# Optimization experiments

Hardware: AMD Instinct MI355X
Metric: run time of the kernel (lower is better)

Reference implementation:

```python
"""Hybrid parallel-head-group backbone (2 layers) for a flow-matching / diffusion generator over latent tokens.

Inputs:
  x     (BATCH, SEQ, D_MODEL)      noisy latent tokens on a grid of width GRID_W (row = t // GRID_W, col = t % GRID_W)
  c     (BATCH, D_MODEL)           per-sample conditioning vector (timestep + pooled condition)
  ctx   (BATCH, CTX_LEN, D_MODEL)  context tokens, an un-noised prefix passing through the same layer weights
  c_ctx (D_MODEL,)                 learned constant conditioning vector for context tokens
  per-layer parameters stacked on a leading DEPTH axis.
Output:
  (BATCH, SEQ, D_MODEL) latent stream after DEPTH layers.

Each layer: adaLN-modulated pre-RMSNorm -> one combined input projection whose columns are split into three
head groups (GQA attention with QK-norm and 2-D axial rotary, multi-scale centred pooling mixer, 2-D Fourier mixer)
-> concatenation -> one output projection -> gated residual; then adaLN-modulated pre-RMSNorm -> SwiGLU FFN -> gated residual.
Context tokens use c_ctx for modulation and only read context tokens; latent queries attend to latent + context keys
in one softmax; pooling / Fourier treat context and latent as separate sequences.
"""
import jax, jax.numpy as jnp
from jax import lax

D_MODEL = 1024
BATCH = 16
SEQ = 4096
DEPTH = 2

GRID_W = 64
CTX_LEN = 256
HEAD_DIM = 64
ATTN_WIDTH = D_MODEL // 2
N_Q_HEADS = ATTN_WIDTH // HEAD_DIM
N_KV_HEADS = N_Q_HEADS // 4
GQA_GROUP = N_Q_HEADS // N_KV_HEADS
KV_WIDTH = N_KV_HEADS * HEAD_DIM
POOL_WINDOWS = (2, 4, 8, 16)
N_POOL_GROUPS = len(POOL_WINDOWS)
POOL_WIDTH = D_MODEL // 4
POOL_GROUP = POOL_WIDTH // N_POOL_GROUPS
N_FOURIER_GROUPS = 4
FOURIER_WIDTH = D_MODEL // 4
FOURIER_GROUP = FOURIER_WIDTH // N_FOURIER_GROUPS
MIX_WIDTH = ATTN_WIDTH + POOL_WIDTH + FOURIER_WIDTH
Q_END = ATTN_WIDTH
K_END = Q_END + KV_WIDTH
KV_END = K_END + KV_WIDTH
POOL_END = KV_END + POOL_WIDTH
IN_WIDTH = POOL_END + FOURIER_WIDTH
D_FF = -(-8 * D_MODEL // (3 * 256)) * 256
Q_BLOCK = 128
ROPE_THETA = 10000.0
EPS = 1e-6


def rms_norm(x, g):
    xf = x.astype(jnp.float32)
    y = xf * lax.rsqrt(jnp.mean(xf * xf, axis=-1, keepdims=True) + EPS)
    return (y * g.astype(jnp.float32)).astype(x.dtype)


def axial_rope_tables(length):
    rows = length // GRID_W
    row_ids = jnp.repeat(jnp.arange(rows), GRID_W).astype(jnp.float32)
    col_ids = jnp.tile(jnp.arange(GRID_W), rows).astype(jnp.float32)
    n_freq = HEAD_DIM // 4
    freqs = ROPE_THETA ** (-jnp.arange(n_freq, dtype=jnp.float32) / n_freq)
    ang = jnp.stack([row_ids[:, None] * freqs, col_ids[:, None] * freqs], axis=1)
    return jnp.cos(ang), jnp.sin(ang)


def apply_rope(x, cos, sin):
    n_freq = HEAD_DIM // 4
    xf = x.astype(jnp.float32).reshape(*x.shape[:-1], 2, 2, n_freq)
    x1, x2 = xf[..., 0, :], xf[..., 1, :]
    cb, sb = cos[None, :, None], sin[None, :, None]
    out = jnp.stack([x1 * cb - x2 * sb, x2 * cb + x1 * sb], axis=-2)
    return out.reshape(x.shape).astype(x.dtype)


def gqa_softmax(qg, k, v):
    s = jnp.einsum('bqgrd,bkgd->bgrqk', qg, k, preferred_element_type=jnp.float32) * (HEAD_DIM ** -0.5)
    p = jax.nn.softmax(s, axis=-1).astype(v.dtype)
    return jnp.einsum('bgrqk,bkgd->bqgrd', p, v)


def latent_attention(q, k, v, k_ctx, v_ctx):
    b, s = q.shape[:2]
    n_blk = s // Q_BLOCK
    k_all = jnp.concatenate([k_ctx, k], axis=1)
    v_all = jnp.concatenate([v_ctx, v], axis=1)
    qb = q.reshape(b, n_blk, Q_BLOCK, N_KV_HEADS, GQA_GROUP, HEAD_DIM).transpose(1, 0, 2, 3, 4, 5)
    o = lax.map(lambda qblk: gqa_softmax(qblk, k_all, v_all), qb)
    return o.transpose(1, 0, 2, 3, 4, 5).reshape(b, s, ATTN_WIDTH)


def context_attention(q, k, v):
    b, cl = q.shape[:2]
    qg = q.reshape(b, cl, N_KV_HEADS, GQA_GROUP, HEAD_DIM)
    return gqa_softmax(qg, k, v).reshape(b, cl, ATTN_WIDTH)


def pool_mix(u, w_pool, pool_scale):
    b, length, _ = u.shape
    ug = u.astype(jnp.float32).reshape(b, length, N_POOL_GROUPS, POOL_GROUP)
    cs = jnp.concatenate([jnp.zeros((b, 1, N_POOL_GROUPS, POOL_GROUP), jnp.float32),
                          jnp.cumsum(ug, axis=1)], axis=1)
    t = jnp.arange(length)
    means = []
    for gi, w in enumerate(POOL_WINDOWS):
        lo = jnp.clip(t - w // 2, 0, length)
        hi = jnp.clip(t + w - w // 2, 0, length)
        cs_g = cs[:, :, gi]
        cnt = (hi - lo).astype(jnp.float32)
        means.append((cs_g[:, hi] - cs_g[:, lo]) / cnt[None, :, None])
    d = jnp.stack(means, axis=2) - ug
    y = jnp.einsum('blgc,gcd->blgd', d, w_pool.astype(jnp.float32)).reshape(b, length, POOL_WIDTH)
    return (y * pool_scale.astype(jnp.float32)).astype(u.dtype)


def fourier_mix(u, w_four):
    b, length, _ = u.shape
    ug = u.astype(jnp.float32).reshape(b, length, N_FOURIER_GROUPS, FOURIER_GROUP)
    f = jnp.fft.fft2(ug, axes=(1, 3), norm='ortho').real
    y = jnp.einsum('blgc,gcd->blgd', f, w_four.astype(jnp.float32))
    return y.reshape(b, length, FOURIER_WIDTH).astype(u.dtype)


def head_rms(x, g):
    return rms_norm(x, g)


def swiglu(h, w_gate_up, w_down):
    gate, up = jnp.split(h @ w_gate_up, 2, axis=-1)
    return (jax.nn.silu(gate) * up) @ w_down


def setup_inputs(seed: int = 0) -> dict:
    key = jax.random.key(seed)
    ks = jax.random.split(key, 18)
    f32 = jnp.float32

    def nrm(k, shape, s):
        return jax.random.normal(k, shape, f32) * s

    return {
        "x": nrm(ks[0], (BATCH, SEQ, D_MODEL), 1.0),
        "c": nrm(ks[1], (BATCH, D_MODEL), 1.0),
        "ctx": nrm(ks[2], (BATCH, CTX_LEN, D_MODEL), 1.0),
        "c_ctx": nrm(ks[3], (D_MODEL,), 1.0),
        "w_ada": nrm(ks[4], (DEPTH, D_MODEL, 6 * D_MODEL), D_MODEL ** -0.5),
        "b_ada": nrm(ks[5], (DEPTH, 6 * D_MODEL), 0.01),
        "g_mix": 1.0 + nrm(ks[6], (DEPTH, D_MODEL), 0.02),
        "g_ffn": 1.0 + nrm(ks[7], (DEPTH, D_MODEL), 0.02),
        "w_in": nrm(ks[8], (DEPTH, D_MODEL, IN_WIDTH), D_MODEL ** -0.5),
        "q_gain": 1.0 + nrm(ks[9], (DEPTH, HEAD_DIM), 0.02),
        "k_gain": 1.0 + nrm(ks[10], (DEPTH, HEAD_DIM), 0.02),
        "w_pool": nrm(ks[11], (DEPTH, N_POOL_GROUPS, POOL_GROUP, POOL_GROUP), POOL_GROUP ** -0.5),
        "pool_scale": 1.0 + nrm(ks[12], (DEPTH, POOL_WIDTH), 0.02),
        "w_four": nrm(ks[13], (DEPTH, N_FOURIER_GROUPS, FOURIER_GROUP, FOURIER_GROUP), FOURIER_GROUP ** -0.5),
        "w_out": nrm(ks[14], (DEPTH, MIX_WIDTH, D_MODEL), MIX_WIDTH ** -0.5),
        "w_gate_up": nrm(ks[15], (DEPTH, D_MODEL, 2 * D_FF), D_MODEL ** -0.5),
        "w_down": nrm(ks[16], (DEPTH, D_FF, D_MODEL), D_FF ** -0.5),
    }


def reference(x, c, ctx, c_ctx, w_ada, b_ada, g_mix, g_ffn, w_in, q_gain, k_gain,
              w_pool, pool_scale, w_four, w_out, w_gate_up, w_down):
    b, s, _ = x.shape
    cl = ctx.shape[1]
    cos, sin = axial_rope_tables(s)
    sc, scc = jax.nn.silu(c), jax.nn.silu(c_ctx)
    for i in range(DEPTH):
        update_ctx = i < DEPTH - 1
        mod_x = (sc @ w_ada[i] + b_ada[i])[:, None, :]
        mod_c = scc @ w_ada[i] + b_ada[i]
        sh1, sc1, ga1, sh2, sc2, ga2 = jnp.split(mod_x, 6, axis=-1)
        csh1, csc1, cga1, csh2, csc2, cga2 = jnp.split(mod_c, 6, axis=-1)

        hx = rms_norm(x, g_mix[i]) * (1.0 + sc1) + sh1
        hc = rms_norm(ctx, g_mix[i]) * (1.0 + csc1) + csh1
        zx = hx @ w_in[i]
        if update_ctx:
            zc = hc @ w_in[i]
            zc_kv = zc[..., Q_END:KV_END]
        else:
            zc_kv = hc @ w_in[i][:, Q_END:KV_END]
        kc = head_rms(zc_kv[..., :KV_WIDTH].reshape(b, cl, N_KV_HEADS, HEAD_DIM), k_gain[i])
        vc = zc_kv[..., KV_WIDTH:].reshape(b, cl, N_KV_HEADS, HEAD_DIM)

        q = apply_rope(head_rms(zx[..., :Q_END].reshape(b, s, N_Q_HEADS, HEAD_DIM), q_gain[i]), cos, sin)
        k = apply_rope(head_rms(zx[..., Q_END:K_END].reshape(b, s, N_KV_HEADS, HEAD_DIM), k_gain[i]), cos, sin)
        v = zx[..., K_END:KV_END].reshape(b, s, N_KV_HEADS, HEAD_DIM)
        mx = jnp.concatenate([
            latent_attention(q, k, v, kc, vc),
            pool_mix(zx[..., KV_END:POOL_END], w_pool[i], pool_scale[i]),
            fourier_mix(zx[..., POOL_END:], w_four[i]),
        ], axis=-1)
        x = x + ga1 * (mx @ w_out[i])

        if update_ctx:
            qc = head_rms(zc[..., :Q_END].reshape(b, cl, N_Q_HEADS, HEAD_DIM), q_gain[i])
            mc = jnp.concatenate([
                context_attention(qc, kc, vc),
                pool_mix(zc[..., KV_END:POOL_END], w_pool[i], pool_scale[i]),
                fourier_mix(zc[..., POOL_END:], w_four[i]),
            ], axis=-1)
            ctx = ctx + cga1 * (mc @ w_out[i])

        fx = rms_norm(x, g_ffn[i]) * (1.0 + sc2) + sh2
        x = x + ga2 * swiglu(fx, w_gate_up[i], w_down[i])
        if update_ctx:
            fc = rms_norm(ctx, g_ffn[i]) * (1.0 + csc2) + csh2
            ctx = ctx + cga2 * swiglu(fc, w_gate_up[i], w_down[i])
    return x
```

## Files before the change

kernel.hip:

```cpp
#include <hip/hip_runtime.h>
#include <hip/hip_bf16.h>
#include <hip/hip_cooperative_groups.h>
#include <cstdio>
#include <cstdint>
#include <cmath>
namespace pg8 {
#define PG8_LAS __attribute__((address_space(3)))
typedef unsigned short bf16_t;
typedef short bf16x8 __attribute__((ext_vector_type(8)));
typedef float f32x4 __attribute__((ext_vector_type(4)));
typedef unsigned u32x4 __attribute__((ext_vector_type(4)));
constexpr int BM = 256, BK = 64, HALF = 128, HTB = HALF * BK * 2  , STAGE_BYTES = 8 * HTB, NXCD = 8, WGM = 8;

__host__ __device__ __forceinline__ int lds_byte(int r, int c) { const int st = (r >> 4) * 2 + (c >> 5), rr = r & 15, cc = c & 31, ob = rr * 64 + cc * 2; return st * 1024 + (ob ^ (((ob >> 9) & 1) << 5)); }
__host__ __device__ __forceinline__ void stage_rc(int b, int& R, int& C) { const int st = b / 1024, sb = b % 1024, swz = sb ^ (((sb >> 9) & 1) << 5); R = (st >> 1) * 16 + swz / 64; C = (st & 1) * 32 + (swz % 64) / 2; }
__host__ __device__ __forceinline__ int perm32(int rho) { const int n = rho >> 4, i = rho & 15; return 8 * (i >> 2) + 4 * n + (i & 3); }

struct Unit { int pm, pn; };
struct Gemm { const bf16_t* A; const bf16_t* Bt; int M, N, K; };

struct StaticOrder {
    int nM, nN, nwg, G, c;
    __host__ __device__ void init(int M, int N, int G_, int c_) { nM = M / BM; nN = N / BM; nwg = nM * nN; G = G_; c = c_; }
    __host__ __device__ bool next(int i, Unit& u) const {
        const long L = (long)i * G + c; if (L >= nwg) return false;
        int wgid = (int)L; { const int q = nwg / NXCD, r = nwg % NXCD, xcd = wgid % NXCD, off = wgid / NXCD; wgid = (xcd < r ? xcd * (q + 1) : r * (q + 1) + (xcd - r) * q) + off; }
        const int nig = WGM * nN, gid = wgid / nig, fm = gid * WGM, gsz = (nM - fm) < WGM ? (nM - fm) : WGM;
        u.pm = fm + ((wgid % nig) % gsz); u.pn = (wgid % nig) / gsz; return true;
    }
    __device__ __forceinline__ void a_ready(const Unit&) const {}
    __device__ __forceinline__ void done(const Unit&) const {}
};

__device__ __forceinline__ unsigned cvt_pk_bf16(float lo, float hi) { unsigned r; asm volatile("v_cvt_pk_bf16_f32 %0, %1, %2" : "=v"(r) : "v"(lo), "v"(hi)); return r; }
typedef float f32x2 __attribute__((ext_vector_type(2)));
constexpr int XROWS = 65536, CTXL = 256, SEQL = 4096, MODW = 6144;
struct EpiIn {
    static constexpr bool PERM = true, AFTER_DRAIN = false;
    bf16_t* Z; bf16_t* PQt; bf16_t* PQtc; int row_off, col_off;
    bf16_t* QP; bf16_t* KP; bf16_t* VP; const float* qg; const float* kg; const PG8_LAS float* rope; float qscale;
    __device__ __forceinline__ void operator()(const f32x4 (&acc)[2][2][4][2], const Unit& u, int wr, int wc, int fr, int fq) const {
        const int gr0 = row_off + u.pm * BM, ct = (col_off >> 8) + u.pn;
        if (ct < 3) {
            const bool isx = gr0 < XROWS, isv = (ct == 2) && (wc >= 2), isq = ct < 2;
            f32x4 gn[2][2];
            { const float* gp = (isq ? qg : kg) + 8 * fq;
#pragma unroll
              for (int bj = 0; bj < 2; ++bj)
#pragma unroll
                  for (int n = 0; n < 2; ++n) gn[bj][n] = *(const f32x4*)(gp + 32 * bj + 4 * n); }
            const float osc = isq ? qscale : 1.0f;
            const int half = fq >> 1, f0 = 8 * (fq & 1);
#pragma unroll
            for (int ai = 0; ai < 2; ++ai)
#pragma unroll
                for (int m = 0; m < 4; ++m) {
                    const int grow = gr0 + ai * HALF + wr * 64 + m * 16 + fr;
                    const int b = isx ? (grow >> 12) : ((grow - XROWS) >> 8), t = isx ? (grow & 4095) : ((grow - XROWS) & 255);
                    const size_t kvrow = (size_t)b * (SEQL + CTXL) + (isx ? CTXL + t : t);
                    if (isv) {
#pragma unroll
                        for (int bj = 0; bj < 2; ++bj) { const f32x4 v0 = acc[ai][bj][m][0], v1 = acc[ai][bj][m][1];
                            u32x4 w; w.x = cvt_pk_bf16(v0[0], v0[1]); w.y = cvt_pk_bf16(v0[2], v0[3]); w.z = cvt_pk_bf16(v1[0], v1[1]); w.w = cvt_pk_bf16(v1[2], v1[3]);
                            *(u32x4*)(VP + kvrow * 128 + (wc - 2) * 64 + 32 * bj + 8 * fq) = w; }
                    } else {
                        float ss = 0.f;
#pragma unroll
                        for (int bj = 0; bj < 2; ++bj)
#pragma unroll
                            for (int n = 0; n < 2; ++n) { const f32x4 v = acc[ai][bj][m][n]; ss += (v[0] * v[0] + v[1] * v[1]) + (v[2] * v[2] + v[3] * v[3]); }
                        ss += __shfl_xor(ss, 16); ss += __shfl_xor(ss, 32);
                        const float rstd = 1.0f / sqrtf(ss * (1.0f / 64.0f) + 1e-6f);
#pragma unroll
                        for (int bj = 0; bj < 2; ++bj) { f32x4 y[2];
#pragma unroll
                            for (int n = 0; n < 2; ++n) y[n] = acc[ai][bj][m][n] * rstd * gn[bj][n];
                            f32x4 pr[2];
#pragma unroll
                            for (int n = 0; n < 2; ++n)
#pragma unroll
                                for (int j = 0; j < 4; ++j) pr[n][j] = __shfl_xor(y[n][j], 32);
                            if (isx) { const int pos = bj == 0 ? (t >> 6) : (t & 63); const PG8_LAS float* cp = rope + pos * 16 + f0;
#pragma unroll
                                for (int n = 0; n < 2; ++n) { const f32x4 c = *(const PG8_LAS f32x4*)(cp + 4 * n), s = *(const PG8_LAS f32x4*)(cp + 1024 + 4 * n);
                                    y[n] = half == 0 ? y[n] * c - pr[n] * s : y[n] * c + pr[n] * s; } }
                            const f32x4 o0 = y[0] * osc, o1 = y[1] * osc;
                            u32x4 w; w.x = cvt_pk_bf16(o0[0], o0[1]); w.y = cvt_pk_bf16(o0[2], o0[3]); w.z = cvt_pk_bf16(o1[0], o1[1]); w.w = cvt_pk_bf16(o1[2], o1[3]);
                            bf16_t* dst = isq ? QP + (size_t)grow * 512 + (ct * 4 + wc) * 64 + 32 * bj + 8 * fq : KP + kvrow * 128 + wc * 64 + 32 * bj + 8 * fq;
                            *(u32x4*)dst = w; }
                    }
                }
        } else if (ct == 3) {
            bf16_t* base = Z + (size_t)(gr0 + wr * 64 + fr) * 1024 + ct * 256 + wc * 32 + 8 * fq;
#pragma unroll
            for (int ai = 0; ai < 2; ++ai)
#pragma unroll
                for (int m = 0; m < 4; ++m) { bf16_t* rowp = base + (size_t)(ai * HALF + m * 16) * 1024;
#pragma unroll
                    for (int bj = 0; bj < 2; ++bj) { const f32x4 v0 = acc[ai][bj][m][0], v1 = acc[ai][bj][m][1];
                        u32x4 w; w.x = cvt_pk_bf16(v0[0], v0[1]); w.y = cvt_pk_bf16(v0[2], v0[3]); w.z = cvt_pk_bf16(v1[0], v1[1]); w.w = cvt_pk_bf16(v1[2], v1[3]);
                        *(u32x4*)(rowp + bj * HALF) = w; } }
        } else {
            const int part = ct - 4; const bool isx = gr0 < XROWS;
            const int b = isx ? (gr0 >> 12) : ((gr0 - XROWS) >> 8);
            const int L = isx ? SEQL : CTXL;
            const int l0 = (isx ? (gr0 & 4095) : 0) + wr * 64 + fr;
            bf16_t* T = isx ? PQt : PQtc;
#pragma unroll
            for (int bj = 0; bj < 2; ++bj)
#pragma unroll
                for (int n = 0; n < 2; ++n)
#pragma unroll
                    for (int j = 0; j < 4; ++j) { const int cc = bj * HALF + wc * 32 + 8 * fq + 4 * n + j;
                        bf16_t* cp = T + ((size_t)((b * 256 + cc) * 2 + part)) * L + l0;
#pragma unroll
                        for (int ai = 0; ai < 2; ++ai)
#pragma unroll
                            for (int m = 0; m < 4; ++m) cp[ai * HALF + m * 16] = (bf16_t)(cvt_pk_bf16(acc[ai][bj][m][n][j], 0.f) & 0xffffu); }
        }
    }
};
struct EpiRes {
    static constexpr bool PERM = true, AFTER_DRAIN = false;
    const float* bx; const float* bc; const bf16_t* bs; bf16_t* os; float* of; const float* gate;
    __device__ __forceinline__ void operator()(const f32x4 (&acc)[2][2][4][2], const Unit& u, int wr, int wc, int fr, int fq) const {
        const bool isx = u.pm < 256;
        const float* gt = gate + (size_t)(isx ? (u.pm >> 4) : 16) * MODW;
        const int col0 = u.pn * BM + wc * 32 + 8 * fq;
        f32x4 gv[2][2];
#pragma unroll
        for (int bj = 0; bj < 2; ++bj)
#pragma unroll
            for (int n = 0; n < 2; ++n) gv[bj][n] = *(const f32x4*)(gt + col0 + bj * HALF + 4 * n);
        const bool bf32 = bx != nullptr, obf = os != nullptr;
#pragma unroll
        for (int ai = 0; ai < 2; ++ai)
#pragma unroll
            for (int m = 0; m < 4; ++m) { const size_t grow = (size_t)u.pm * BM + ai * HALF + wr * 64 + m * 16 + fr;
#pragma unroll
                for (int bj = 0; bj < 2; ++bj) { const size_t off = grow * 1024 + col0 + bj * HALF; f32x4 b0, b1;
                    if (bf32) { const float* bp = isx ? bx + off : bc + (off - (size_t)XROWS * 1024); b0 = *(const f32x4*)bp; b1 = *(const f32x4*)(bp + 4); }
                    else { const u32x4 w = *(const u32x4*)(bs + off);
                        b0 = (f32x4){__builtin_bit_cast(float, w.x << 16), __builtin_bit_cast(float, w.x & 0xffff0000u), __builtin_bit_cast(float, w.y << 16), __builtin_bit_cast(float, w.y & 0xffff0000u)};
                        b1 = (f32x4){__builtin_bit_cast(float, w.z << 16), __builtin_bit_cast(float, w.z & 0xffff0000u), __builtin_bit_cast(float, w.w << 16), __builtin_bit_cast(float, w.w & 0xffff0000u)}; }
                    const f32x4 o0 = b0 + gv[bj][0] * acc[ai][bj][m][0], o1 = b1 + gv[bj][1] * acc[ai][bj][m][1];
                    if (obf) { u32x4 w; w.x = cvt_pk_bf16(o0[0], o0[1]); w.y = cvt_pk_bf16(o0[2], o0[3]); w.z = cvt_pk_bf16(o1[0], o1[1]); w.w = cvt_pk_bf16(o1[2], o1[3]); *(u32x4*)(os + off) = w; }
                    else { *(f32x4*)(of + off) = o0; *(f32x4*)(of + off + 4) = o1; } } }
    }
};
struct EpiSwiglu {
    static constexpr bool PERM = true, AFTER_DRAIN = false;
    bf16_t* H;
    __device__ __forceinline__ void operator()(const f32x4 (&acc)[2][2][4][2], const Unit& u, int wr, int wc, int fr, int fq) const {
        bf16_t* base = H + (size_t)(u.pm * BM + wr * 64 + fr) * 2816 + u.pn * HALF + wc * 32 + 8 * fq;
#pragma unroll
        for (int ai = 0; ai < 2; ++ai)
#pragma unroll
            for (int m = 0; m < 4; ++m) { float r[8];
#pragma unroll
                for (int n = 0; n < 2; ++n)
#pragma unroll
                    for (int j = 0; j < 4; ++j) { const float g = acc[ai][0][m][n][j], up = acc[ai][1][m][n][j];
                        r[n * 4 + j] = g * __builtin_amdgcn_rcpf(1.0f + __builtin_amdgcn_exp2f(-1.4426950408889634f * g)) * up; }
                u32x4 w; w.x = cvt_pk_bf16(r[0], r[1]); w.y = cvt_pk_bf16(r[2], r[3]); w.z = cvt_pk_bf16(r[4], r[5]); w.w = cvt_pk_bf16(r[6], r[7]);
                *(u32x4*)(base + (size_t)(ai * HALF + m * 16) * 2816) = w; }
    }
};
struct EpiFour {
    static constexpr bool PERM = true, AFTER_DRAIN = false;
    bf16_t* MX; int rowbase, L; float scale;
    __device__ __forceinline__ void operator()(const f32x4 (&acc)[2][2][4][2], const Unit& u, int wr, int wc, int fr, int fq) const {
        bf16_t* base = MX + (size_t)(rowbase + u.pn * L + u.pm * BM + wr * 64 + fr) * 1024 + 768 + wc * 32 + 8 * fq;
#pragma unroll
        for (int ai = 0; ai < 2; ++ai)
#pragma unroll
            for (int m = 0; m < 4; ++m) { bf16_t* rowp = base + (size_t)(ai * HALF + m * 16) * 1024;
#pragma unroll
                for (int bj = 0; bj < 2; ++bj) { const f32x4 v0 = acc[ai][bj][m][0] * scale, v1 = acc[ai][bj][m][1] * scale;
                    u32x4 w; w.x = cvt_pk_bf16(v0[0], v0[1]); w.y = cvt_pk_bf16(v0[2], v0[3]); w.z = cvt_pk_bf16(v1[0], v1[1]); w.w = cvt_pk_bf16(v1[2], v1[3]);
                    *(u32x4*)(rowp + bj * HALF) = w; } }
    }
};
template <class Epi, class Sched, bool ALIGN_EPI = false, bool SP2 = false>
__device__ __forceinline__ void gemm_phase(PG8_LAS unsigned char* lds, const Gemm g, const Sched& S, const Epi& E) {
    int tid_l = threadIdx.x; asm volatile("" : "+v"(tid_l)); const int tid = tid_l, wid = __builtin_amdgcn_readfirstlane(tid >> 6), lane = tid & 63, wr = wid >> 2, wc = wid & 3, fr = lane & 15, fq = lane >> 4;
    const int K = g.K, nt = K / BK;
    unsigned voffA[2], voffB[2];
#pragma unroll
    for (int i = 0; i < 2; ++i) { int R, C; stage_rc(tid * 16 + i * 8192, R, C); const int Rb = Epi::PERM ? ((R & ~31) + perm32(R & 31)) : R;
        voffA[i] = (unsigned)(R * K + C) * 2u; voffB[i] = (unsigned)(Rb * K + C) * 2u; }
    const size_t kstep = (size_t)(BK * 2);
    const size_t hstep = (size_t)HALF * K * 2;
    const size_t tstep = 2 * hstep;
    const unsigned ldsw = (unsigned)wid * 1024u;
    const int aoff = lds_byte(wr * 64 + fr, fq * 8), boff = lds_byte(wc * 32 + fr, fq * 8);
#define PG8_SA(b, h) (((b) * 2 + (h)) * HTB)
#define PG8_SB(b, h) ((4 + (b) * 2 + (h)) * HTB)
#define PG8_STAGE(bufoff, gbase, voff) do { _Pragma("unroll") for (int _i = 0; _i < 2; ++_i) \
        __builtin_amdgcn_global_load_lds((const unsigned*)((const char*)(gbase) + (voff)[_i]), (PG8_LAS unsigned*)(lds + (bufoff) + ldsw + _i * 8192), 16, 0, 0); } while (0)
#define PG8_LDA(dst, b, h) do { _Pragma("unroll") for (int m = 0; m < 4; ++m) _Pragma("unroll") for (int k = 0; k < 2; ++k) dst[m][k] = *(const PG8_LAS bf16x8*)(lds + PG8_SA(b, h) + aoff + m * 2048 + k * 1024); } while (0)
#define PG8_LDB(dst, b, h) do { _Pragma("unroll") for (int n = 0; n < 2; ++n) _Pragma("unroll") for (int k = 0; k < 2; ++k) dst[n][k] = *(const PG8_LAS bf16x8*)(lds + PG8_SB(b, h) + boff + n * 2048 + k * 1024); } while (0)
#define PG8_MMA(ai, bj, At, Bt) do { __builtin_amdgcn_s_setprio(1); _Pragma("unroll") for (int m = 0; m < 4; ++m) _Pragma("unroll") for (int n = 0; n < 2; ++n) _Pragma("unroll") for (int k = 0; k < 2; ++k) \
        acc[ai][bj][m][n] = __builtin_amdgcn_mfma_f32_16x16x32_bf16(Bt[n][k], At[m][k], acc[ai][bj][m][n], 0, 0, 0); __builtin_amdgcn_s_setprio(0); } while (0)
#define PG8_WAIT_V(n) asm volatile("s_waitcnt vmcnt(" #n ")" ::: "memory")
#define PG8_WAIT_L(n) asm volatile("s_waitcnt lgkmcnt(" #n ")" ::: "memory")
#define PG8_BAR __builtin_amdgcn_s_barrier()
#define PG8_SCHED __builtin_amdgcn_sched_barrier(0)
    Unit cur, nxt; int ui = 0;
    if (!S.next(0, cur)) return;
    f32x4 acc[2][2][4][2];
#pragma unroll
    for (int a = 0; a < 2; ++a)
#pragma unroll
        for (int b = 0; b < 2; ++b)
#pragma unroll
            for (int m = 0; m < 4; ++m)
#pragma unroll
                for (int n = 0; n < 2; ++n) acc[a][b][m][n] = (f32x4){0.f, 0.f, 0.f, 0.f};
    bf16x8 At[4][2], B0[2][2], B1[2][2];
    const char* cA = (const char*)g.A + (size_t)cur.pm * tstep; const char* cB = (const char*)g.Bt + (size_t)cur.pn * tstep;
    S.a_ready(cur);
    if constexpr (SP2) {
        PG8_STAGE(PG8_SB(0, 0), cB, voffB); PG8_STAGE(PG8_SB(0, 1), cB + hstep, voffB); PG8_STAGE(PG8_SA(0, 0), cA, voffA); PG8_STAGE(PG8_SA(0, 1), cA + hstep, voffA);
        if (wr == 1) PG8_BAR;
        PG8_WAIT_V(2); PG8_BAR;
        PG8_STAGE(PG8_SB(1, 0), cB + kstep, voffB); PG8_STAGE(PG8_SA(1, 0), cA + kstep, voffA); PG8_STAGE(PG8_SB(1, 1), cB + hstep + kstep, voffB);
        PG8_WAIT_V(6); PG8_BAR;
    } else {
        PG8_STAGE(PG8_SB(0, 0), cB, voffB); PG8_STAGE(PG8_SA(0, 0), cA, voffA); PG8_STAGE(PG8_SB(0, 1), cB + hstep, voffB); PG8_STAGE(PG8_SA(0, 1), cA + hstep, voffA);
        if (wr == 1) PG8_BAR;
        PG8_WAIT_V(4); PG8_BAR;
        PG8_STAGE(PG8_SB(1, 0), cB + kstep, voffB); PG8_STAGE(PG8_SA(1, 0), cA + kstep, voffA); PG8_STAGE(PG8_SB(1, 1), cB + hstep + kstep, voffB);
        PG8_WAIT_V(6); PG8_BAR;
    }
    for (;;) {
        const bool has_next = S.next(ui + 1, nxt);
        const char* nA = has_next ? (const char*)g.A + (size_t)nxt.pm * tstep : cA; const char* nB = has_next ? (const char*)g.Bt + (size_t)nxt.pn * tstep : cB;
        for (int t = 0; t < nt; t += 2) {
            const bool last = (t == nt - 2);
            const char* a1 = cA + (size_t)(t + 1) * kstep;
            const char* a2 = last ? nA : cA + (size_t)(t + 2) * kstep; const char* b2 = last ? nB : cB + (size_t)(t + 2) * kstep;
            const char* a3 = a2 + kstep; const char* b3 = b2 + kstep;
            if (last && has_next) S.a_ready(nxt);
            if constexpr (SP2) {
            PG8_LDB(B0, 0, 0); PG8_LDB(B1, 0, 1); PG8_SCHED; PG8_LDA(At, 0, 0); PG8_STAGE(PG8_SA(1, 1), a1 + hstep, voffA);
            PG8_WAIT_V(8); PG8_WAIT_L(0); PG8_BAR; PG8_MMA(0, 0, At, B0); PG8_MMA(0, 1, At, B1); PG8_BAR; PG8_SCHED;
            PG8_LDA(At, 0, 1); PG8_STAGE(PG8_SB(0, 0), b2, voffB); PG8_STAGE(PG8_SB(0, 1), b2 + hstep, voffB); PG8_STAGE(PG8_SA(0, 0), a2, voffA);
            PG8_WAIT_V(8); PG8_WAIT_L(0); PG8_BAR; PG8_MMA(1, 0, At, B0); PG8_MMA(1, 1, At, B1); PG8_BAR; PG8_SCHED;
            PG8_LDB(B0, 1, 0); PG8_LDB(B1, 1, 1); PG8_SCHED; PG8_LDA(At, 1, 0); PG8_STAGE(PG8_SA(0, 1), a2 + hstep, voffA);
            PG8_WAIT_V(8); PG8_WAIT_L(0); PG8_BAR; PG8_MMA(0, 0, At, B0); PG8_MMA(0, 1, At, B1); PG8_BAR; PG8_SCHED;
            PG8_LDA(At, 1, 1); PG8_STAGE(PG8_SB(1, 0), b3, voffB); PG8_STAGE(PG8_SB(1, 1), b3 + hstep, voffB); PG8_STAGE(PG8_SA(1, 0), a3, voffA);
            PG8_WAIT_V(8); PG8_WAIT_L(0); PG8_BAR; PG8_MMA(1, 0, At, B0); PG8_MMA(1, 1, At, B1); PG8_BAR; PG8_SCHED;
            } else {
            PG8_LDB(B0, 0, 0); PG8_SCHED; PG8_LDA(At, 0, 0); PG8_STAGE(PG8_SA(1, 1), a1 + hstep, voffA);
            PG8_WAIT_L(8); PG8_BAR; PG8_WAIT_L(0); PG8_MMA(0, 0, At, B0); PG8_BAR; PG8_SCHED;
            PG8_LDB(B1, 0, 1); PG8_STAGE(PG8_SB(0, 0), b2, voffB);
            PG8_BAR; PG8_WAIT_L(0); PG8_MMA(0, 1, At, B1); PG8_BAR;
            PG8_LDA(At, 0, 1); PG8_STAGE(PG8_SA(0, 0), a2, voffA);
            PG8_BAR; PG8_WAIT_L(0); PG8_MMA(1, 0, At, B0); PG8_BAR; PG8_SCHED;
            PG8_STAGE(PG8_SB(0, 1), b2 + hstep, voffB);
            PG8_WAIT_V(6); PG8_BAR; PG8_MMA(1, 1, At, B1); PG8_BAR;
            PG8_LDB(B0, 1, 0); PG8_SCHED; PG8_LDA(At, 1, 0); PG8_STAGE(PG8_SA(0, 1), a2 + hstep, voffA);
            PG8_WAIT_L(8); PG8_BAR; PG8_WAIT_L(0); PG8_MMA(0, 0, At, B0); PG8_BAR; PG8_SCHED;
            PG8_LDB(B1, 1, 1); PG8_STAGE(PG8_SB(1, 0), b3, voffB);
            PG8_BAR; PG8_WAIT_L(0); PG8_MMA(0, 1, At, B1); PG8_BAR;
            PG8_LDA(At, 1, 1); PG8_STAGE(PG8_SA(1, 0), a3, voffA);
            PG8_BAR; PG8_WAIT_L(0); PG8_MMA(1, 0, At, B0); PG8_BAR; PG8_SCHED;
            PG8_STAGE(PG8_SB(1, 1), b3 + hstep, voffB);
            PG8_WAIT_V(6); PG8_BAR; PG8_MMA(1, 1, At, B1); PG8_BAR;
            }
        }
        if constexpr (ALIGN_EPI) { if (wr == 0) PG8_BAR; }
        if constexpr (!Epi::AFTER_DRAIN) { E(acc, cur, wr, wc, fr, fq); S.done(cur); }
        if (!has_next) break;
#pragma unroll
        for (int a = 0; a < 2; ++a)
#pragma unroll
            for (int b = 0; b < 2; ++b)
#pragma unroll
                for (int m = 0; m < 4; ++m)
#pragma unroll
                    for (int n = 0; n < 2; ++n) acc[a][b][m][n] = (f32x4){0.f, 0.f, 0.f, 0.f};
        cur = nxt; cA = nA; cB = nB; ++ui;
        if constexpr (ALIGN_EPI) { if (wr == 1) PG8_BAR; }
    }
    PG8_WAIT_V(0);
    if constexpr (!ALIGN_EPI) { if (wr == 0) PG8_BAR; }
    PG8_BAR;
    if constexpr (Epi::AFTER_DRAIN) { E.fused(acc, cur, wr, wc, fr, fq, lds, wid, lane); S.done(cur); }
#undef PG8_SA
#undef PG8_SB
#undef PG8_STAGE
#undef PG8_LDA
#undef PG8_LDB
#undef PG8_MMA
#undef PG8_WAIT_V
#undef PG8_WAIT_L
#undef PG8_BAR
#undef PG8_SCHED
}
}
namespace attn_body {
using bf16=__hip_bfloat16;
using bf16x8=__attribute__((ext_vector_type(8)))short;
using s16x4=__attribute__((ext_vector_type(4)))short;
using f32x16=__attribute__((ext_vector_type(16)))float;
using u32x4=__attribute__((ext_vector_type(4)))unsigned;
constexpr int D=64,QPITCH=512,KVPITCH=128,OPITCH=1024;
constexpr int NW=8,QBLK=32,QB=QBLK*NW,KVBLK=64;

__device__ __forceinline__ int crow(int r,int hi){return (r&3)+8*(r>>2)+4*hi;}
#define SBAR() __builtin_amdgcn_sched_barrier(0)
__device__ __forceinline__ void cmask(f32x16&p0,f32x16&p1,int jb,int qrel,int hi){
  const float NEG=-INFINITY; int kb=64*jb+4*hi;
  #pragma unroll
  for(int r=0;r<16;++r){int kv=kb+(r&3)+8*(r>>2); if(kv>qrel)p0[r]=NEG; if(kv+32>qrel)p1[r]=NEG;}
}

constexpr int NSLOT=3, SLOTB=8192;
constexpr int LDS_K=0, LDS_V=NSLOT*SLOTB, LDS_WS=2*NSLOT*SLOTB, LDS_OST=LDS_WS+NW*64*4, LDS_BYTES=LDS_OST+NW*4096;
constexpr float C2=0.125f*1.4426950408889634f;
__device__ __forceinline__ void glds16(const void*gsrc,unsigned lds_dst){unsigned keep;
  asm volatile("s_mov_b32 %0, m0\n\ts_mov_b32 m0, %2\n\ts_nop 0\n\tglobal_load_lds_dwordx4 %1, off\n\ts_mov_b32 m0, %0":"=&s"(keep):"v"(gsrc),"s"(lds_dst):"memory");}
__device__ __forceinline__ float max3f(float a,float b,float c){float r;asm("v_max3_f32 %0, %1, %2, %3":"=v"(r):"v"(a),"v"(b),"v"(c));return r;}
__device__ __forceinline__ float max2f(float a,float b){float r;asm("v_max_f32_e32 %0, %1, %2":"=v"(r):"v"(a),"v"(b));return r;}
__device__ __forceinline__ float fadd_s(float a,float b){float r;asm("v_add_f32_e32 %0, %1, %2":"=v"(r):"v"(a),"v"(b));return r;}
__device__ __forceinline__ float fsub_s(float a,float b){float r;asm("v_sub_f32_e32 %0, %1, %2":"=v"(r):"v"(a),"v"(b));return r;}
typedef float f32x2_t __attribute__((ext_vector_type(2))); typedef __bf16 bf16x2_t __attribute__((ext_vector_type(2)));
__device__ __forceinline__ unsigned cvtpk_s(float lo,float hi){f32x2_t v={lo,hi};bf16x2_t b=__builtin_convertvector(v,bf16x2_t);return __builtin_bit_cast(unsigned,b);}
#define WAIT_BAR(N) asm volatile("s_waitcnt vmcnt(" #N ") lgkmcnt(0)\n\ts_barrier":::"memory")

__device__ __forceinline__ void qkt(f32x16&p0,f32x16&p1,const char*Kslot,const bf16x8*qr,const f32x16&negm,int r32,int hi){
  const char*kb=Kslot+hi*1024+r32*16;
  #pragma unroll
  for(int d0=0;d0<4;++d0){
    const bf16x8 b0=*reinterpret_cast<const bf16x8*>(kb+d0*2048);
    const bf16x8 b1=*reinterpret_cast<const bf16x8*>(kb+d0*2048+512);
    if(d0==0){p0=__builtin_amdgcn_mfma_f32_32x32x16_bf16(b0,qr[0],negm,0,0,0);p1=__builtin_amdgcn_mfma_f32_32x32x16_bf16(b1,qr[0],negm,0,0,0);}
    else{p0=__builtin_amdgcn_mfma_f32_32x32x16_bf16(b0,qr[d0],p0,0,0,0);p1=__builtin_amdgcn_mfma_f32_32x32x16_bf16(b1,qr[d0],p1,0,0,0);}}
}
typedef __attribute__((address_space(3))) const char* lds_cptr;
typedef short v4i16_t __attribute__((ext_vector_type(4)));
__device__ __forceinline__ void kload8(bf16x8*kf,lds_cptr kp){
  kf[0]=*(const __attribute__((address_space(3))) bf16x8*)(kp);      kf[1]=*(const __attribute__((address_space(3))) bf16x8*)(kp+512);
  kf[2]=*(const __attribute__((address_space(3))) bf16x8*)(kp+2048); kf[3]=*(const __attribute__((address_space(3))) bf16x8*)(kp+2560);
  kf[4]=*(const __attribute__((address_space(3))) bf16x8*)(kp+4096); kf[5]=*(const __attribute__((address_space(3))) bf16x8*)(kp+4608);
  kf[6]=*(const __attribute__((address_space(3))) bf16x8*)(kp+6144); kf[7]=*(const __attribute__((address_space(3))) bf16x8*)(kp+6656);
}
__device__ __forceinline__ void kload2(bf16x8*kf,lds_cptr kp,int j){ kf[2*j]=*(const __attribute__((address_space(3))) bf16x8*)(kp+j*2048); kf[2*j+1]=*(const __attribute__((address_space(3))) bf16x8*)(kp+j*2048+512); }
__device__ __forceinline__ s16x4 vtr(lds_cptr p){ return __builtin_bit_cast(s16x4,__builtin_amdgcn_ds_read_tr16_b64_v4i16((__attribute__((address_space(3))) v4i16_t*)p)); }
__device__ __forceinline__ float rowmax(const f32x16&p0,const f32x16&p1){
  float a=max3f(p0[0],p0[1],p1[0]),b=max3f(p0[2],p0[3],p1[1]);a=max3f(a,p1[2],p1[3]);
  #pragma unroll
  for(int r=4;r<16;r+=4){a=max3f(a,p0[r],p0[r+1]);b=max3f(b,p0[r+2],p0[r+3]);a=max3f(a,p1[r],p1[r+1]);b=max3f(b,p1[r+2],p1[r+3]);}
  const float m=max2f(a,b);
  auto rr=__builtin_amdgcn_permlane32_swap(__float_as_uint(m),__float_as_uint(m),false,false);
  return max2f(__uint_as_float(rr[0]),__uint_as_float(rr[1]));
}
__device__ __forceinline__ void pv(f32x16*o,int vb,bf16x8 pa0,bf16x8 pa1,bf16x8 pa2,bf16x8 pa3){
  #pragma unroll
  for(int d0=0;d0<2;++d0){s16x4 lo[4],hi[4];
    #pragma unroll
    for(int ks=0;ks<4;++ks){
      asm volatile("ds_read_b64_tr_b16 %0,%1 offset:%c2":"=&v"(lo[ks]):"v"(vb),"i"(d0*4096+ks*1024):"memory");
      asm volatile("ds_read_b64_tr_b16 %0,%1 offset:%c2":"=&v"(hi[ks]):"v"(vb),"i"(d0*4096+ks*1024+512):"memory");}
    asm volatile("s_waitcnt lgkmcnt(0)":::"memory");SBAR();
    #define PK(k) (bf16x8){lo[k][0],lo[k][1],lo[k][2],lo[k][3],hi[k][0],hi[k][1],hi[k][2],hi[k][3]}
    o[d0]=__builtin_amdgcn_mfma_f32_32x32x16_bf16(pa0,PK(0),o[d0],0,0,0);
    o[d0]=__builtin_amdgcn_mfma_f32_32x32x16_bf16(pa1,PK(1),o[d0],0,0,0);
    o[d0]=__builtin_amdgcn_mfma_f32_32x32x16_bf16(pa2,PK(2),o[d0],0,0,0);
    o[d0]=__builtin_amdgcn_mfma_f32_32x32x16_bf16(pa3,PK(3),o[d0],0,0,0);
    #undef PK
  }
}

#ifndef ATTN_STORE16
#define ATTN_STORE16(p,v) (*(u32x4*)(p)=(v))
#endif
template<int THRL> __device__ __forceinline__ void attn_unit(const bf16*Qu,const bf16*__restrict__ Kh,const bf16*__restrict__ Vh,bf16*Ou,const int NT,char*shm){
  int tid_l=threadIdx.x; asm volatile("":"+v"(tid_l)); const int tid=tid_l,lane=tid&63,r32=lane&31,hi=lane>>5; const int wid=__builtin_amdgcn_readfirstlane(tid>>6);
  const bf16*Qw=Qu+(long)(wid*QBLK)*QPITCH;
  const unsigned lds0=(unsigned)(uintptr_t)shm;
  float*wsf=(float*)(shm+LDS_WS)+wid*64;
  const bf16*ksrc=Kh+(long)lane*KVPITCH+wid*8;
  const bf16*vsrc=Vh+(long)(16*(wid&3)+(lane>>2))*KVPITCH+(wid>>2)*32+(lane&3)*8;
  const unsigned kdst=lds0+LDS_K+wid*1024, vdst=lds0+LDS_V+wid*1024;
  #define DMA_K(t,slot) glds16(ksrc+(long)(t)*KVBLK*KVPITCH,(unsigned)__builtin_amdgcn_readfirstlane(kdst+(slot)))
  #define DMA_V(t,slot) glds16(vsrc+(long)(t)*KVBLK*KVPITCH,(unsigned)__builtin_amdgcn_readfirstlane(vdst+(slot)))
  const int vb0=(int)(lds0+LDS_V)+((lane>>4)&1)*32+(lane&3)*8+(4*hi+((lane&15)>>2))*64;
  const char*Kbase=shm+LDS_K; bf16x8 kf[8];
  const lds_cptr shm3=(lds_cptr)shm; const lds_cptr kp0=shm3+LDS_K+hi*1024+r32*16; const lds_cptr vp0=shm3+LDS_V+((lane>>4)&1)*32+(lane&3)*8+(4*hi+((lane&15)>>2))*64;
  DMA_K(0,0);DMA_V(0,0);DMA_K(1,SLOTB);
  bf16x8 qr[4];
  #pragma unroll
  for(int d0=0;d0<4;++d0)qr[d0]=*reinterpret_cast<const bf16x8*>(&Qw[(long)r32*QPITCH+d0*16+hi*8]);
  float mhat=0.f,l_reg=0.f;f32x16 o[2];o[0]=f32x16{};o[1]=f32x16{};f32x16 negm=f32x16{};asm volatile("":"+v"(negm));
  #define CMASK(P0,P1,t) do{}while(0)
  bool resc=false;
  #define START(P0,P1) do{ const float rm=rowmax(P0,P1); resc=false; \
    { const float dl=rm; mhat=fadd_s(mhat,dl); \
      _Pragma("unroll") for(int r=0;r<16;++r){P0[r]=fsub_s(P0[r],dl);P1[r]=fsub_s(P1[r],dl);} \
      _Pragma("unroll") for(int r=0;r<16;++r)negm[r]=-mhat; asm volatile("":"+v"(negm)); } \
    _Pragma("unroll") for(int r=0;r<16;++r)P0[r]=__builtin_amdgcn_exp2f(P0[r]); }while(0)
  #define RESC() do{ if(resc){ asm volatile("s_waitcnt lgkmcnt(0)":::"memory"); \
      _Pragma("unroll") for(int d_=0;d_<2;++d_) _Pragma("unroll") for(int r=0;r<16;++r)o[d_][r]*=wsf[crow(r,hi)]; } }while(0)
  f32x16 pA0,pA1,pB0,pB1;
  int sl_prev=0,sl_cur=0,sl_next=SLOTB;
  #define ROT() do{sl_prev=sl_cur;sl_cur=sl_next;sl_next=(sl_next==(NSLOT-1)*SLOTB)?0:sl_next+SLOTB;}while(0)
  DMA_K(2,2*SLOTB);
  WAIT_BAR(3);
  qkt(pA0,pA1,Kbase,qr,negm,r32,hi);asm volatile("s_nop 15\n\ts_nop 7":"+v"(pA0),"+v"(pA1));CMASK(pA0,pA1,0);
  START(pA0,pA1);
  _Pragma("unroll") for(int r=0;r<16;++r)pA1[r]=__builtin_amdgcn_exp2f(pA1[r]);
  WAIT_BAR(0);
  DMA_K(3,0);DMA_V(1,SLOTB);
  ROT();
  kload8(kf,kp0+sl_cur);
  WAIT_BAR(2);
  s16x4 vlo[8],vhi[8]; u32x4 pw0,pw1,pw2,pw3;
  #define PKW(P,B) cvtpk_s(P[B],P[B+1])
  #define PAF(k) __builtin_bit_cast(bf16x8,pw##k)
  #define VFR(i) (bf16x8){vlo[i][0],vlo[i][1],vlo[i][2],vlo[i][3],vhi[i][0],vhi[i][1],vhi[i][2],vhi[i][3]}
  #define PIN(x) asm volatile("":"+v"(x))
  #define MX3(a,b,c) __builtin_fmaxf(__builtin_fmaxf((a),(b)),(c))
  #define GAPA(MF,A0,A1,A2,A3,W0,W1,PW) do{ MF; sacc+=A0; sacc+=A1; sacc+=A2; sacc+=A3; PIN(sacc); W0; W1; PIN(PW); SBAR(); }while(0)
  #define EX(v) __builtin_amdgcn_exp2f(v)
  #define GAPB(MF,X,B) do{ MF; X[B]=EX(X[B]); X[B+1]=EX(X[B+1]); X[B+2]=EX(X[B+2]); X[B+3]=EX(X[B+3]); PIN(X); SBAR(); }while(0)
  #define VRD(i) do{ vlo[i]=vtr(vp_+(((i)>>2)*4096+((i)&3)*1024)); vhi[i]=vtr(vp_+(((i)>>2)*4096+((i)&3)*1024+512)); }while(0)
  #define KRD(G,j) do{ if(G){ kload2(kf,kp0+sl_next,j); SBAR(); } }while(0)
  #define STEP(C0,C1,P0,P1,t,GK,GV,GL) do{ SBAR(); \
    const lds_cptr vp_=vp0+sl_prev; \
    VRD(0); SBAR(); float sacc=(P0[0]+P0[1]); \
    GAPA(C0=__builtin_amdgcn_mfma_f32_32x32x16_bf16(kf[0],qr[0],negm,0,0,0), P0[2],P0[3],P0[4],P0[5],     pw0[0]=PKW(P0,0), pw0[1]=PKW(P0,2), pw0); \
    VRD(4); SBAR(); GAPA(C1=__builtin_amdgcn_mfma_f32_32x32x16_bf16(kf[1],qr[0],negm,0,0,0), P0[6],P0[7],P0[8],P0[9],     pw0[2]=PKW(P0,4), pw0[3]=PKW(P0,6), pw0); \
    VRD(1); SBAR(); GAPA(C0=__builtin_amdgcn_mfma_f32_32x32x16_bf16(kf[2],qr[1],C0,0,0,0),   P0[10],P0[11],P0[12],P0[13], pw1[0]=PKW(P0,8), pw1[1]=PKW(P0,10), pw1); \
    VRD(5); SBAR(); GAPA(C1=__builtin_amdgcn_mfma_f32_32x32x16_bf16(kf[3],qr[1],C1,0,0,0),   P0[14],P0[15],P1[0],P1[1],   pw1[2]=PKW(P0,12),pw1[3]=PKW(P0,14), pw1); \
    VRD(2); SBAR(); GAPA(C0=__builtin_amdgcn_mfma_f32_32x32x16_bf16(kf[4],qr[2],C0,0,0,0),   P1[2],P1[3],P1[4],P1[5],     pw2[0]=PKW(P1,0), pw2[1]=PKW(P1,2), pw2); \
    VRD(6); SBAR(); GAPA(C1=__builtin_amdgcn_mfma_f32_32x32x16_bf16(kf[5],qr[2],C1,0,0,0),   P1[6],P1[7],P1[8],P1[9],     pw2[2]=PKW(P1,4), pw2[3]=PKW(P1,6), pw2); \
    VRD(3); SBAR(); GAPA(C0=__builtin_amdgcn_mfma_f32_32x32x16_bf16(kf[6],qr[3],C0,0,0,0),   P1[10],P1[11],P1[12],P1[13], pw3[0]=PKW(P1,8), pw3[1]=PKW(P1,10), pw3); \
    VRD(7); SBAR(); GAPA(C1=__builtin_amdgcn_mfma_f32_32x32x16_bf16(kf[7],qr[3],C1,0,0,0),   P1[14],P1[15],0.f,0.f,       pw3[2]=PKW(P1,12),pw3[3]=PKW(P1,14), pw3); \
    l_reg+=sacc; \
    if(GK){DMA_K((t)+3,sl_cur);} if(GV){DMA_V((t)+1,sl_next);} \
    CMASK(C0,C1,t); \
    { float a=MX3(C0[0],C0[1],C1[0]),b=MX3(C0[2],C0[3],C1[1]); a=MX3(a,C1[2],C1[3]); \
      _Pragma("unroll") for(int r=4;r<16;r+=4){a=MX3(a,C0[r],C0[r+1]);b=MX3(b,C0[r+2],C0[r+3]);a=MX3(a,C1[r],C1[r+1]);b=MX3(b,C1[r+2],C1[r+3]);} \
      float rm=__builtin_fmaxf(a,b); { auto rr=__builtin_amdgcn_permlane32_swap(__float_as_uint(rm),__float_as_uint(rm),false,false); rm=__builtin_fmaxf(__uint_as_float(rr[0]),__uint_as_float(rr[1])); } \
      resc=false; \
      if(__builtin_expect(__any(rm>(float)THRL),0)){ const float dl=__builtin_fmaxf(rm,0.f); mhat+=dl; \
        _Pragma("unroll") for(int r=0;r<16;++r){C0[r]-=dl;C1[r]-=dl;} \
        _Pragma("unroll") for(int r=0;r<16;++r)negm[r]=-mhat; asm volatile("":"+v"(negm)); \
        const float f=__builtin_amdgcn_exp2f(-dl); l_reg*=f; if(hi==0)wsf[r32]=f; resc=true; } } \
    SBAR(); \
    GAPB(o[0]=__builtin_amdgcn_mfma_f32_32x32x16_bf16(PAF(0),VFR(0),o[0],0,0,0), C0,0); \
    GAPB(o[1]=__builtin_amdgcn_mfma_f32_32x32x16_bf16(PAF(0),VFR(4),o[1],0,0,0), C0,4); \
    KRD(GL,0); GAPB(o[0]=__builtin_amdgcn_mfma_f32_32x32x16_bf16(PAF(1),VFR(1),o[0],0,0,0), C0,8); \
    KRD(GL,1); GAPB(o[1]=__builtin_amdgcn_mfma_f32_32x32x16_bf16(PAF(1),VFR(5),o[1],0,0,0), C0,12); \
    KRD(GL,2); GAPB(o[0]=__builtin_amdgcn_mfma_f32_32x32x16_bf16(PAF(2),VFR(2),o[0],0,0,0), C1,0); \
    KRD(GL,3); GAPB(o[1]=__builtin_amdgcn_mfma_f32_32x32x16_bf16(PAF(2),VFR(6),o[1],0,0,0), C1,4); \
    GAPB(o[0]=__builtin_amdgcn_mfma_f32_32x32x16_bf16(PAF(3),VFR(3),o[0],0,0,0), C1,8); \
    GAPB(o[1]=__builtin_amdgcn_mfma_f32_32x32x16_bf16(PAF(3),VFR(7),o[1],0,0,0), C1,12); \
    }while(0)
  int t=1;
  #undef CMASK
  #define CMASK(P0,P1,t) do{}while(0)
  for(;t+5<NT;t+=2){
    STEP(pB0,pB1,pA0,pA1,t,true,true,true);     WAIT_BAR(2); RESC(); ROT();
    STEP(pA0,pA1,pB0,pB1,t+1,true,true,true);   WAIT_BAR(2); RESC(); ROT();
  }
  #undef CMASK
  #define CMASK(P0,P1,t) do{}while(0)
  #define ENDW(tt) do{ if((tt)+3<NT){WAIT_BAR(2);} else if((tt)+2<NT){WAIT_BAR(1);} else {WAIT_BAR(0);} }while(0)
  for(;t+1<NT;t+=2){
    STEP(pB0,pB1,pA0,pA1,t,(t+3<NT),(t+1<NT),(t+1<NT));       ENDW(t);   RESC(); ROT();
    STEP(pA0,pA1,pB0,pB1,t+1,(t+4<NT),(t+2<NT),(t+2<NT));     ENDW(t+1); RESC(); ROT();
  }
  STEP(pB0,pB1,pA0,pA1,NT-1,false,false,false); RESC();
  { float sacc=pB0[0]+pB0[1]; _Pragma("unroll") for(int r=2;r<16;++r)sacc+=pB0[r]; _Pragma("unroll") for(int r=0;r<16;++r)sacc+=pB1[r]; l_reg+=sacc;
    pw0=(u32x4){PKW(pB0,0),PKW(pB0,2),PKW(pB0,4),PKW(pB0,6)};pw1=(u32x4){PKW(pB0,8),PKW(pB0,10),PKW(pB0,12),PKW(pB0,14)};pw2=(u32x4){PKW(pB1,0),PKW(pB1,2),PKW(pB1,4),PKW(pB1,6)};pw3=(u32x4){PKW(pB1,8),PKW(pB1,10),PKW(pB1,12),PKW(pB1,14)};
    SBAR(); pv(o,vb0+sl_cur,PAF(0),PAF(1),PAF(2),PAF(3)); }
  #undef PKW
  #undef PAF
  #undef VFR
  #undef PIN
  #undef MX3
  #undef GAPA
  #undef GAPB
  #undef EX
  #undef VRD
  #undef KRD
  #undef STEP
  #undef ENDW
  {auto rr=__builtin_amdgcn_permlane32_swap(__float_as_uint(l_reg),__float_as_uint(l_reg),false,false);l_reg=__uint_as_float(rr[0])+__uint_as_float(rr[1]);}
  if(hi==0)wsf[32+r32]=l_reg;asm volatile("s_waitcnt lgkmcnt(0)":::"memory");
  float rli[16];
  #pragma unroll
  for(int r=0;r<16;++r)rli[r]=__builtin_amdgcn_rcpf(wsf[32+crow(r,hi)]);
  bf16*Ow=Ou+(long)(wid*QBLK)*OPITCH;
  { bf16*stg=(bf16*)(shm+LDS_OST)+wid*2048;
    #pragma unroll
    for(int r=0;r<16;++r){const int orow=crow(r,hi);
      #pragma unroll
      for(int d0=0;d0<2;++d0)stg[orow*64+d0*32+r32]=__float2bfloat16(o[d0][r]*rli[r]);}
    asm volatile("s_waitcnt lgkmcnt(0)":::"memory");
    #pragma unroll
    for(int i=0;i<4;++i){const int row=i*8+(lane>>3),ch=lane&7; const u32x4 v=*(const u32x4*)(stg+row*64+ch*8); ATTN_STORE16(Ow+(long)row*OPITCH+ch*8,v);} }
  asm volatile("s_waitcnt lgkmcnt(0)\n\ts_barrier":::"memory");
  #undef DMA_K
  #undef DMA_V
  #undef CMASK
  #undef START
  #undef RESC
  #undef ROT
}
#undef SBAR
#undef WAIT_BAR
}
namespace cg = cooperative_groups;
#define LAS __attribute__((address_space(3)))
typedef unsigned short bf16;
typedef unsigned v4u __attribute__((ext_vector_type(4)));
typedef unsigned v2u __attribute__((ext_vector_type(2)));
typedef float f32x4 __attribute__((ext_vector_type(4)));
constexpr int NWAVES = 8, NTHR = 512;
constexpr int DMODEL = 1024, NBATCH = 16, SEQ = 4096, CTX = 256, MXR = NBATCH * SEQ, MCR = NBATCH * CTX, MTR = MXR + MCR;
constexpr int NIN = 1536, DFF = 2816, NGU = 5632, KVL = SEQ + CTX, INW = 1280, MODW_ = 6144;
constexpr size_t MiB = 1u << 20;
constexpr size_t WS_MOD = 0, WS_WIN = 1 * MiB, WS_WOUT = 7 * MiB, WS_WGU = 11 * MiB, WS_WDN = 33 * MiB, WS_TRIG = 44 * MiB, WS_TRIGC = 108 * MiB,
                 WS_CX = 109 * MiB, WS_KP = 125 * MiB, WS_VP = 142 * MiB, WS_HX = 159 * MiB, WS_Z = 295 * MiB, WS_PQT = 431 * MiB, WS_PQTC = 495 * MiB,
                 WS_QP = 499 * MiB, WS_MX = 567 * MiB, WS_H = 295 * MiB, WS_XS = 703 * MiB, WS_PQF = 839 * MiB, WS_PQFC = 871 * MiB, WS_END = 873 * MiB, WS_CTL = 896 * 1024, CTL_BYTES = 16384;
static_assert(WS_H + (size_t)MTR * DFF * 2 <= WS_END && WS_MX + (size_t)MTR * 1024 * 2 <= WS_END && WS_KP + (size_t)NBATCH * KVL * 128 * 2 <= WS_VP, "ws map");
constexpr int LDS_BYTES = 147456;
constexpr float QSCALE = 0.125f * 1.4426950408889634f;

struct P { const float *x, *c, *ctx, *c_ctx, *w_ada, *b_ada, *g_mix, *g_ffn, *w_in, *q_gain, *k_gain, *w_pool, *pool_scale, *w_four, *w_out, *w_gate_up, *w_down; float* out; unsigned char* ws; };

__device__ __forceinline__ unsigned f2bf(float f) { unsigned u = __builtin_bit_cast(unsigned, f); return (u + 0x7fffu + ((u >> 16) & 1u)) >> 16; }
__device__ __forceinline__ unsigned pk2(float lo, float hi) { return f2bf(lo) | (f2bf(hi) << 16); }
__device__ __forceinline__ float bf2f(unsigned short h) { return __builtin_bit_cast(float, (unsigned)h << 16); }
__device__ __forceinline__ float wave_sum(float v) {
#pragma unroll
    for (int o = 1; o < 64; o <<= 1) v += __shfl_xor(v, o);
    return v;
}

__device__ __forceinline__ void p0_mod(const P& p, LAS unsigned char* lds, int tid, int wave, int lane) {
    LAS float* sc = (LAS float*)lds;
    LAS float* red = (LAS float*)(lds + 69632);
    float* MOD = (float*)(p.ws + WS_MOD);
    if ((int)blockIdx.x >= 192) return;
    for (int i = tid; i < 17 * 1024; i += NTHR) { const int r = i >> 10, k = i & 1023; const float v = r < 16 ? p.c[r * 1024 + k] : p.c_ctx[k]; sc[i] = v / (1.0f + __expf(-v)); }
    __syncthreads();
    for (int it = blockIdx.x; it < 192; it += gridDim.x) {
        const int layer = it / 96, n0 = (it % 96) * 64;
        float acc[17];
#pragma unroll
        for (int r = 0; r < 17; ++r) acc[r] = 0.f;
        const float* W = p.w_ada + ((size_t)layer * 1024 + wave * 128) * MODW_ + n0 + lane;
        for (int kc = 0; kc < 128; kc += 16) { float wv[16];
#pragma unroll
            for (int j = 0; j < 16; ++j) wv[j] = W[(size_t)(kc + j) * MODW_];
#pragma unroll
            for (int j = 0; j < 16; ++j)
#pragma unroll
                for (int r = 0; r < 17; ++r) acc[r] += sc[r * 1024 + wave * 128 + kc + j] * wv[j]; }
#pragma unroll
        for (int r = 0; r < 17; ++r) red[(wave * 17 + r) * 64 + lane] = acc[r];
        __syncthreads();
        for (int i = tid; i < 17 * 64; i += NTHR) { const int r = i >> 6, l = i & 63; float s = p.b_ada[layer * MODW_ + n0 + l];
#pragma unroll
            for (int w = 0; w < 8; ++w) s += red[(w * 17 + r) * 64 + l];
            MOD[((size_t)layer * 17 + r) * MODW_ + n0 + l] = s; }
        __syncthreads();
    }
}
__device__ __forceinline__ void p0_comp(const P& p, LAS unsigned char* lds, int tid) {
    LAS float* M2 = (LAS float*)lds;
    LAS float* tile = (LAS float*)(lds + 16384);
    for (int it = (int)gridDim.x - 1 - (int)blockIdx.x; it < 192; it += gridDim.x) {
        const int kc = it & 7, g = (it >> 3) & 3, ty = (it >> 5) % 3, layer = it / 96;
        const int k0 = kc * 128;
        LAS float* wfs = (LAS float*)(lds + 49664);
        if (ty != 0) { for (int i = tid; i < 4096; i += NTHR) wfs[i] = p.w_four[(size_t)(layer * 4 + g) * 4096 + i]; __syncthreads(); }
        for (int i = tid; i < 4096; i += NTHR) { const int c = i >> 6, d = i & 63; float v;
            if (ty == 0) v = p.w_pool[((size_t)(layer * 4 + g) * 64 + c) * 64 + d] * p.pool_scale[layer * 256 + g * 64 + d];
            else { v = 0.f;
#pragma unroll 8
                for (int m = 0; m < 64; ++m) { const float rev = (float)((m * c) & 63) * (1.0f / 64.0f); const float t = ty == 1 ? __builtin_amdgcn_cosf(rev) : __builtin_amdgcn_sinf(rev); v += t * wfs[m * 64 + d]; } }
            M2[i] = v; }
        const int srccol = (ty == 0 ? 768 : 1024) + g * 64;
        for (int i = tid; i < 128 * 64; i += NTHR) { const int kk = i >> 6, c = i & 63; tile[kk * 65 + c] = p.w_in[((size_t)layer * 1024 + k0 + kk) * INW + srccol + c]; }
        __syncthreads();
        { const int d = tid & 63, kg = tid >> 6;
          bf16* dst = (bf16*)(p.ws + WS_WIN) + ((size_t)layer * NIN + 768 + ty * 256 + g * 64 + d) * 1024 + k0 + kg * 16;
          float o[16];
#pragma unroll
          for (int j = 0; j < 16; ++j) o[j] = 0.f;
          for (int c = 0; c < 64; ++c) { const float mv = M2[c * 64 + d];
#pragma unroll
              for (int j = 0; j < 16; ++j) o[j] += tile[(kg * 16 + j) * 65 + c] * mv; }
          v4u w0, w1; w0.x = pk2(o[0], o[1]); w0.y = pk2(o[2], o[3]); w0.z = pk2(o[4], o[5]); w0.w = pk2(o[6], o[7]);
          w1.x = pk2(o[8], o[9]); w1.y = pk2(o[10], o[11]); w1.z = pk2(o[12], o[13]); w1.w = pk2(o[14], o[15]);
          *(v4u*)dst = w0; *(v4u*)(dst + 8) = w1; }
        __syncthreads();
    }
}
__device__ __forceinline__ void tr_item(const float* W, int ldw, int c0, int k0, bf16* WT, int K, int r0, LAS float* scr, int lane) {
#pragma unroll 8
    for (int i = 0; i < 32; ++i) { const int kk = 2 * i + (lane >> 5); scr[kk * 33 + (lane & 31)] = W[(size_t)(k0 + kk) * ldw + c0 + (lane & 31)]; }
    asm volatile("s_waitcnt lgkmcnt(0)" ::: "memory");
    const int c = lane & 7;
#pragma unroll
    for (int j = 0; j < 4; ++j) { const int n = (lane >> 3) + 8 * j; const LAS float* s = scr + (8 * c) * 33 + n;
        v4u o; o.x = pk2(s[0 * 33], s[1 * 33]); o.y = pk2(s[2 * 33], s[3 * 33]); o.z = pk2(s[4 * 33], s[5 * 33]); o.w = pk2(s[6 * 33], s[7 * 33]);
        *(v4u*)(WT + (size_t)(r0 + n) * K + k0 + 8 * c) = o; }
    asm volatile("s_waitcnt lgkmcnt(0)" ::: "memory");
}
__device__ __forceinline__ void p0_transposes(const P& p, LAS unsigned char* lds, int wave, int lane) {
    LAS float* scr = (LAS float*)(lds + wave * 16384);
    const int gw = blockIdx.x * NWAVES + wave, NGW = gridDim.x * NWAVES;
    constexpr int I_IN = 24 * 16, I_OUT = 32 * 16, I_GU = 176 * 16, I_DN = 32 * 44, I_L = I_IN + I_OUT + I_GU + I_DN;
    for (int it = gw; it < 2 * I_L; it += NGW) {
        const int layer = it / I_L; int r = it % I_L;
        if (r < I_IN) { const int nb = r % 24, kb = r / 24; tr_item(p.w_in + (size_t)layer * 1024 * INW, INW, nb * 32, kb * 64, (bf16*)(p.ws + WS_WIN) + (size_t)layer * NIN * 1024, 1024, (nb >> 3) * 256 + 128 * (nb & 1) + 32 * ((nb & 7) >> 1), scr, lane); continue; } r -= I_IN;
        if (r < I_OUT) { const int nb = r % 32, kb = r / 32; tr_item(p.w_out + (size_t)layer * 1024 * 1024, 1024, nb * 32, kb * 64, (bf16*)(p.ws + WS_WOUT) + (size_t)layer * 1024 * 1024, 1024, nb * 32, scr, lane); continue; } r -= I_OUT;
        if (r < I_GU) { const int nb = r % 176, kb = r / 176; const int n0 = nb * 32; const int j = n0 < DFF ? n0 : n0 - DFF; const int drow = (j >> 7) * 256 + (n0 < DFF ? 0 : 128) + (j & 127);
            tr_item(p.w_gate_up + (size_t)layer * 1024 * NGU, NGU, n0, kb * 64, (bf16*)(p.ws + WS_WGU) + (size_t)layer * NGU * 1024, 1024, drow, scr, lane); continue; } r -= I_GU;
        { const int nb = r % 32, kb = r / 32; tr_item(p.w_down + (size_t)layer * DFF * 1024, 1024, nb * 32, kb * 64, (bf16*)(p.ws + WS_WDN) + (size_t)layer * 1024 * DFF, DFF, nb * 32, scr, lane); }
    }
}
__device__ __forceinline__ void p0_trig(const P& p, int tid) {
    const int gt = blockIdx.x * NTHR + tid, NGT = gridDim.x * NTHR;
    bf16* T = (bf16*)(p.ws + WS_TRIG);
    for (int it = gt; it < 4096 * 512; it += NGT) { const int k = it >> 9, c8 = (it & 511) * 8;
        float v[8];
#pragma unroll
        for (int jj = 0; jj < 8; ++jj) { const int j = c8 + jj; const bool isS = j > 2048; const int l = isS ? j - 2048 : j; const float rev = (float)((k * l) & 4095) * (1.0f / 4096.0f); v[jj] = isS ? -__builtin_amdgcn_sinf(rev) : __builtin_amdgcn_cosf(rev); }
        v4u w; w.x = pk2(v[0], v[1]); w.y = pk2(v[2], v[3]); w.z = pk2(v[4], v[5]); w.w = pk2(v[6], v[7]);
        *(v4u*)(T + (size_t)k * 4096 + c8) = w; }
    bf16* TC = (bf16*)(p.ws + WS_TRIGC);
    for (int it = gt; it < 256 * 32; it += NGT) { const int k = it >> 5, c8 = (it & 31) * 8;
        float v[8];
#pragma unroll
        for (int jj = 0; jj < 8; ++jj) { const int j = c8 + jj; const bool isS = j > 128; const int l = isS ? j - 128 : j; const float rev = (float)((k * l) & 255) * (1.0f / 256.0f); v[jj] = isS ? -__builtin_amdgcn_sinf(rev) : __builtin_amdgcn_cosf(rev); }
        v4u w; w.x = pk2(v[0], v[1]); w.y = pk2(v[2], v[3]); w.z = pk2(v[4], v[5]); w.w = pk2(v[6], v[7]);
        *(v4u*)(TC + (size_t)k * 256 + c8) = w; }
}
__device__ __forceinline__ void norm_phase(const float* sx, const float* scx, int nrows, const float* g, const float* modl, int shift_chunk, int scale_chunk, bf16* HX, int wave, int lane) {
    constexpr int R = 2;
    const int gw = blockIdx.x * NWAVES + wave, NGW = gridDim.x * NWAVES;
    f32x4 gm[4];
#pragma unroll
    for (int j = 0; j < 4; ++j) gm[j] = *(const f32x4*)(g + 256 * j + 4 * lane);
    for (int m0 = gw * R; m0 < nrows; m0 += NGW * R) {
        f32x4 v[R][4];
#pragma unroll
        for (int e = 0; e < R; ++e) { const int m = m0 + e; const float* xrow = m < MXR ? sx + (size_t)m * 1024 : scx + (size_t)(m - MXR) * 1024;
#pragma unroll
            for (int j = 0; j < 4; ++j) v[e][j] = *(const f32x4*)(xrow + 256 * j + 4 * lane); }
#pragma unroll
        for (int e = 0; e < R; ++e) { const int m = m0 + e; const float* md = modl + (size_t)(m < MXR ? (m >> 12) : 16) * MODW_;
            float s = 0.f;
#pragma unroll
            for (int j = 0; j < 4; ++j) s += (v[e][j].x * v[e][j].x + v[e][j].y * v[e][j].y) + (v[e][j].z * v[e][j].z + v[e][j].w * v[e][j].w);
            const float rstd = 1.0f / sqrtf(wave_sum(s) * (1.0f / 1024.0f) + 1e-6f);
#pragma unroll
            for (int j = 0; j < 4; ++j) { const f32x4 scv = *(const f32x4*)(md + scale_chunk * 1024 + 256 * j + 4 * lane), shv = *(const f32x4*)(md + shift_chunk * 1024 + 256 * j + 4 * lane);
                const f32x4 y = v[e][j] * rstd * gm[j] * (scv + 1.0f) + shv;
                v2u w; w.x = pk2(y.x, y.y); w.y = pk2(y.z, y.w);
                *(v2u*)(HX + (size_t)m * 1024 + 256 * j + 4 * lane) = w; } }
    }
}
__device__ __forceinline__ void norm_phase_bf16(const bf16* XS, int nrows, const float* g, const float* modl, int shift_chunk, int scale_chunk, bf16* HX, int wave, int lane) {
    constexpr int R = 4;
    const int gw = blockIdx.x * NWAVES + wave, NGW = gridDim.x * NWAVES;
    f32x4 gm[4];
#pragma unroll
    for (int j = 0; j < 4; ++j) gm[j] = *(const f32x4*)(g + 16 * lane + 4 * j);
    for (int m0 = gw * R; m0 < nrows; m0 += NGW * R) {
        v4u ra[R][2];
#pragma unroll
        for (int e = 0; e < R; ++e) { const bf16* xr = XS + (size_t)(m0 + e) * 1024 + lane * 16; ra[e][0] = *(const v4u*)xr; ra[e][1] = *(const v4u*)(xr + 8); }
#pragma unroll
        for (int e = 0; e < R; ++e) { const int m = m0 + e; const float* md = modl + (size_t)(m < MXR ? (m >> 12) : 16) * MODW_;
            const v4u r0 = ra[e][0], r1 = ra[e][1];
            f32x4 v[4];
            v[0] = (f32x4){__builtin_bit_cast(float, r0.x << 16), __builtin_bit_cast(float, r0.x & 0xffff0000u), __builtin_bit_cast(float, r0.y << 16), __builtin_bit_cast(float, r0.y & 0xffff0000u)};
            v[1] = (f32x4){__builtin_bit_cast(float, r0.z << 16), __builtin_bit_cast(float, r0.z & 0xffff0000u), __builtin_bit_cast(float, r0.w << 16), __builtin_bit_cast(float, r0.w & 0xffff0000u)};
            v[2] = (f32x4){__builtin_bit_cast(float, r1.x << 16), __builtin_bit_cast(float, r1.x & 0xffff0000u), __builtin_bit_cast(float, r1.y << 16), __builtin_bit_cast(float, r1.y & 0xffff0000u)};
            v[3] = (f32x4){__builtin_bit_cast(float, r1.z << 16), __builtin_bit_cast(float, r1.z & 0xffff0000u), __builtin_bit_cast(float, r1.w << 16), __builtin_bit_cast(float, r1.w & 0xffff0000u)};
            float s = 0.f;
#pragma unroll
            for (int j = 0; j < 4; ++j) s += (v[j].x * v[j].x + v[j].y * v[j].y) + (v[j].z * v[j].z + v[j].w * v[j].w);
            const float rstd = 1.0f / sqrtf(wave_sum(s) * (1.0f / 1024.0f) + 1e-6f);
            unsigned o[8];
#pragma unroll
            for (int j = 0; j < 4; ++j) { const f32x4 scv = *(const f32x4*)(md + scale_chunk * 1024 + 16 * lane + 4 * j), shv = *(const f32x4*)(md + shift_chunk * 1024 + 16 * lane + 4 * j);
                const f32x4 y = v[j] * rstd * gm[j] * (scv + 1.0f) + shv; o[2 * j] = pk2(y.x, y.y); o[2 * j + 1] = pk2(y.z, y.w); }
            bf16* hp = HX + (size_t)m * 1024 + lane * 16;
            *(v4u*)hp = (v4u){o[0], o[1], o[2], o[3]}; *(v4u*)(hp + 8) = (v4u){o[4], o[5], o[6], o[7]}; }
    }
}
__device__ __forceinline__ void prep_phase(const P& p, int layer, LAS unsigned char* lds, int tid, int wave, int lane, int cu, int ncu) {
    const bf16* Z = (const bf16*)(p.ws + WS_Z); bf16* MX = (bf16*)(p.ws + WS_MX);
    const int gw = cu * NWAVES + wave, NGW = ncu * NWAVES;
    { const int nrows = layer == 0 ? MTR : MXR;
      for (int it = gw; it < nrows / 4; it += NGW) {
        const int m = it * 4 + (lane >> 4), c = lane & 15;
        const bool isx = m < MXR;
        const int t = isx ? (m & 4095) : ((m - MXR) & 255), L = isx ? SEQ : CTX;
        const int w = 2 << (c >> 2);
        int lo = t - (w >> 1); if (lo < 0) lo = 0; int hi = t + w - (w >> 1); if (hi > L) hi = L;
        const bf16* zb = Z + (size_t)(m - t) * 1024 + 768 + c * 16;
        float a[16];
#pragma unroll
        for (int f = 0; f < 16; ++f) a[f] = 0.f;
        float sv[16];
        { const v4u q0 = *(const v4u*)(zb + (size_t)t * 1024), q1 = *(const v4u*)(zb + (size_t)t * 1024 + 8);
          const unsigned ww[8] = {q0.x, q0.y, q0.z, q0.w, q1.x, q1.y, q1.z, q1.w};
#pragma unroll
          for (int j = 0; j < 8; ++j) { sv[2 * j] = __builtin_bit_cast(float, ww[j] << 16); sv[2 * j + 1] = __builtin_bit_cast(float, ww[j] & 0xffff0000u); } }
#pragma unroll
        for (int ib = 0; ib < 16; ib += 8) { v4u q0[8], q1[8];
#pragma unroll
            for (int i = 0; i < 8; ++i) { int tt = lo + ib + i; if (tt > hi - 1) tt = hi - 1; q0[i] = *(const v4u*)(zb + (size_t)tt * 1024); q1[i] = *(const v4u*)(zb + (size_t)tt * 1024 + 8); }
#pragma unroll
            for (int i = 0; i < 8; ++i) { const float wgt = (lo + ib + i < hi) ? 1.0f : 0.0f;
                const unsigned ww[8] = {q0[i].x, q0[i].y, q0[i].z, q0[i].w, q1[i].x, q1[i].y, q1[i].z, q1[i].w};
#pragma unroll
                for (int j = 0; j < 8; ++j) { a[2 * j] += wgt * __builtin_bit_cast(float, ww[j] << 16); a[2 * j + 1] += wgt * __builtin_bit_cast(float, ww[j] & 0xffff0000u); } } }
        const float inv = 1.0f / (float)(hi - lo);
        v4u w0, w1;
        w0.x = pk2(a[0] * inv - sv[0], a[1] * inv - sv[1]); w0.y = pk2(a[2] * inv - sv[2], a[3] * inv - sv[3]); w0.z = pk2(a[4] * inv - sv[4], a[5] * inv - sv[5]); w0.w = pk2(a[6] * inv - sv[6], a[7] * inv - sv[7]);
        w1.x = pk2(a[8] * inv - sv[8], a[9] * inv - sv[9]); w1.y = pk2(a[10] * inv - sv[10], a[11] * inv - sv[11]); w1.z = pk2(a[12] * inv - sv[12], a[13] * inv - sv[13]); w1.w = pk2(a[14] * inv - sv[14], a[15] * inv - sv[15]);
        bf16* o = MX + (size_t)m * 1024 + 512 + c * 16; *(v4u*)o = w0; *(v4u*)(o + 8) = w1;
      } }
    __syncthreads();
    { LAS unsigned short* row = (LAS unsigned short*)(lds + wave * 16384);
      const bf16* PQT = (const bf16*)(p.ws + WS_PQT); const bf16* PQTC = (const bf16*)(p.ws + WS_PQTC); bf16* PQF = (bf16*)(p.ws + WS_PQF); bf16* PQFC = (bf16*)(p.ws + WS_PQFC);
      const int ntot = layer == 0 ? 8192 : 4096;
      for (int it = gw; it < ntot; it += NGW) {
        const bool isx = it < 4096; const int n = isx ? it : it - 4096, L = isx ? SEQ : CTX, H2 = L >> 1;
        const bf16* src = isx ? PQT + (size_t)n * 8192 : PQTC + (size_t)n * 512;
        bf16* dst = isx ? PQF + (size_t)n * 4096 : PQFC + (size_t)n * 256;
        for (int c = lane; c < L / 4; c += 64) *(LAS v4u*)(row + c * 8) = *(const v4u*)(src + c * 8);
        asm volatile("s_waitcnt vmcnt(0) lgkmcnt(0)" ::: "memory");
        for (int c = lane; c < L / 8; c += 64) { const int j0 = c * 8; float o[8];
#pragma unroll
            for (int jj = 0; jj < 8; ++jj) { const int j = j0 + jj; const bool lowh = j <= H2; const int l = j - H2;
                const int ia = lowh ? j : L + l, ib = lowh ? L - j : 2 * L - l;
                const float va = bf2f(row[ia]), vb = bf2f(row[ib]);
                const float sg = lowh ? ((j == 0 || j == H2) ? 0.0f : 1.0f) : -1.0f;
                o[jj] = va + sg * vb; }
            v4u w; w.x = pk2(o[0], o[1]); w.y = pk2(o[2], o[3]); w.z = pk2(o[4], o[5]); w.w = pk2(o[6], o[7]);
            *(v4u*)(dst + j0) = w; }
        asm volatile("s_waitcnt lgkmcnt(0)" ::: "memory");
      } }
    __syncthreads();
}

typedef __attribute__((address_space(1))) unsigned gu32;
#define RLX_AGENT __ATOMIC_RELAXED, __HIP_MEMORY_SCOPE_AGENT
#define XB_TMO      128
#define XB_XCNT(j)  (256  + 64 * (j))
#define XB_XSUB(j)  (1280 + 64 * (j))
#define XB_XGEN(j)  (2304 + 64 * (j))
#define XB_TOP      3328
#define XB_TOPGEN   3392
#define XCD_BAR_WORDS 3456
#define XB_SPIN_CAP (1u << 18)

__device__ __forceinline__ unsigned xb_ld(unsigned* p)              { return __hip_atomic_load(p, __ATOMIC_RELAXED, __HIP_MEMORY_SCOPE_AGENT); }
__device__ __forceinline__ unsigned xb_add(unsigned* p, unsigned v) { return __hip_atomic_fetch_add(p, v, __ATOMIC_RELAXED, __HIP_MEMORY_SCOPE_AGENT); }
__device__ __forceinline__ unsigned xb_xcc_id() { return (unsigned)__builtin_amdgcn_s_getreg((3 << 11) | 20) & 0xFu; }
#define XB_SPIN(cond, bar) do { unsigned _sp = 0; while (cond) { __builtin_amdgcn_s_sleep(1); \
    if ((++_sp & 255u) == 0u) { if (xb_ld(&(bar)[XB_TMO])) break; if (_sp > XB_SPIN_CAP) { atomicAdd(&(bar)[XB_TMO], 1u); break; } } } } while (0)

struct XcdBarrier {
    unsigned* bar; unsigned x;
    volatile LAS unsigned* st;
};

__device__ __forceinline__ XcdBarrier xcd_barrier_post(unsigned* bar, volatile LAS unsigned* st) {
    XcdBarrier b; b.bar = bar; b.x = xb_xcc_id(); b.st = st;
    if (threadIdx.x == 0) (void)xb_add(&bar[XB_XCNT(b.x)], 1u);
    return b;
}
__device__ __forceinline__ void xcd_barrier_complete(unsigned* bar, unsigned x, unsigned& nloc, unsigned& nx) {
    const unsigned G = gridDim.x * gridDim.y * gridDim.z;
    unsigned sum, cnt, mine, sp = 0u;
    for (;;) {
        sum = 0u; cnt = 0u; mine = 0u;
#pragma unroll
        for (unsigned j = 0; j < 16; ++j) { const unsigned c = xb_ld(&bar[XB_XCNT(j)]); sum += c; cnt += (c > 0u) ? 1u : 0u; mine = (j == x) ? c : mine; }
        if (sum == G) break;
        __builtin_amdgcn_s_sleep(1);
        if ((++sp & 255u) == 0u) { if (xb_ld(&bar[XB_TMO])) break; if (sp > XB_SPIN_CAP) { atomicAdd(&bar[XB_TMO], 1u); break; } }
    }
    nloc = mine > 0u ? mine : 1u; nx = cnt > 0u ? cnt : 1u;
}

__device__ __forceinline__ void xcd_barrier(const XcdBarrier& b) {
    asm volatile("s_waitcnt vmcnt(0)" ::: "memory");
    __syncthreads();
    if (threadIdx.x == 0) {
        unsigned* bar = b.bar;
        __builtin_amdgcn_s_waitcnt(0);
        unsigned nloc = b.st[0], nx = b.st[1];
        if (nloc == 0u) { xcd_barrier_complete(bar, b.x, nloc, nx); b.st[0] = nloc; b.st[1] = nx; }
        const unsigned old = xb_add(&bar[XB_XSUB(b.x)], 1u);
        const unsigned gen = old / nloc;
        if (old + 1u == (gen + 1u) * nloc) {
            __builtin_amdgcn_fence(__ATOMIC_RELEASE, "agent");
            asm volatile("s_waitcnt vmcnt(0)" ::: "memory");
            const unsigned og = xb_add(&bar[XB_TOP], 1u);
            const unsigned tg = og / nx;
            if (og + 1u == (tg + 1u) * nx) xb_add(&bar[XB_TOPGEN], 1u);
            else XB_SPIN(xb_ld(&bar[XB_TOPGEN]) == tg, bar);
            __builtin_amdgcn_fence(__ATOMIC_ACQUIRE, "agent");
            xb_add(&bar[XB_XGEN(b.x)], 1u);
            asm volatile("s_waitcnt vmcnt(0)" ::: "memory");
        } else {
            XB_SPIN(xb_ld(&bar[XB_XGEN(b.x)]) == gen, bar);
            __builtin_amdgcn_fence(__ATOMIC_ACQUIRE, "agent");
            asm volatile("s_waitcnt vmcnt(0)" ::: "memory");
        }
    }
    __syncthreads();
}

__global__ void __launch_bounds__(NTHR, 2) mk_fwd(P p) {
    extern __shared__ __attribute__((aligned(16))) unsigned char lds_raw[];
    LAS unsigned char* lds = (LAS unsigned char*)lds_raw;
    cg::grid_group grid = cg::this_grid();
    if (p.ws == nullptr) grid.sync();
    volatile LAS unsigned* bst = (volatile LAS unsigned*)(lds + 131072 + 64);
    if (threadIdx.x < 2) bst[threadIdx.x] = 0u;
    __syncthreads();
    const XcdBarrier xbar = xcd_barrier_post((unsigned*)(p.ws + WS_CTL), bst);
#define GRID_SYNC() xcd_barrier(xbar)
#define FRESH_IDS() int tid = threadIdx.x; asm volatile("" : "+v"(tid)); const int lane = tid & 63, wave = __builtin_amdgcn_readfirstlane(tid >> 6); int bx = blockIdx.x; asm volatile("" : "+s"(bx)); \
    const int vcu = (G % 8 == 0) ? (bx % 8) * (G / 8) + bx / 8 : bx; (void)lane; (void)wave; (void)vcu
    const int G = gridDim.x;
    unsigned char* ws = p.ws;
    float* MOD = (float*)(ws + WS_MOD);
    bf16* HX = (bf16*)(ws + WS_HX); bf16* Zb = (bf16*)(ws + WS_Z); bf16* MXb = (bf16*)(ws + WS_MX); bf16* Hb = (bf16*)(ws + WS_H);
    bf16* PQT = (bf16*)(ws + WS_PQT); bf16* PQTC = (bf16*)(ws + WS_PQTC); bf16* XS = (bf16*)(ws + WS_XS);
    const attn_body::bf16* QPb = (const attn_body::bf16*)(ws + WS_QP); const attn_body::bf16* KPb = (const attn_body::bf16*)(ws + WS_KP); const attn_body::bf16* VPb = (const attn_body::bf16*)(ws + WS_VP);

    LAS float* ropeT = (LAS float*)(lds + 131072 + 1024);
    for (int i = threadIdx.x; i < 1024; i += NTHR) { const int pos = i >> 4, f = i & 15; const float fr = expf(-(float)f * (1.0f / 16.0f) * 9.210340371976184f); const float a = (float)pos * fr; float rev = a * 0.15915494309189535f; rev -= floorf(rev);
        ropeT[i] = __builtin_amdgcn_cosf(rev); ropeT[1024 + i] = __builtin_amdgcn_sinf(rev); }
    __syncthreads();
    { FRESH_IDS();
    p0_mod(p, lds, tid, wave, lane);
    __syncthreads();
    p0_comp(p, lds, tid);
    __syncthreads();
    p0_transposes(p, lds, wave, lane);
    p0_trig(p, tid); }
    GRID_SYNC();

    for (int layer = 0; layer < 2; ++layer) {
        const bool upd = layer == 0;
        const float* modl = MOD + (size_t)layer * 17 * MODW_;
        const bf16* WIN = (const bf16*)(ws + WS_WIN) + (size_t)layer * NIN * 1024;
        const bf16* WOUT = (const bf16*)(ws + WS_WOUT) + (size_t)layer * 1024 * 1024;
        const bf16* WGU = (const bf16*)(ws + WS_WGU) + (size_t)layer * NGU * 1024;
        const bf16* WDN = (const bf16*)(ws + WS_WDN) + (size_t)layer * 1024 * DFF;
        { FRESH_IDS(); if (layer == 0) norm_phase(p.x, p.ctx, MTR, p.g_mix, modl, 0, 1, HX, wave, lane); else norm_phase_bf16(XS, MTR, p.g_mix + 1024, modl, 0, 1, HX, wave, lane); }
        GRID_SYNC();
        { FRESH_IDS();
            pg8::EpiIn E{Zb, PQT, PQTC, 0, 0, (bf16*)(ws + WS_QP), (bf16*)(ws + WS_KP), (bf16*)(ws + WS_VP), p.q_gain + layer * 64, p.k_gain + layer * 64, ropeT, QSCALE};
            if (upd) { pg8::Gemm g{HX, WIN, MTR, NIN, 1024}; pg8::StaticOrder S; S.init(MTR, NIN, G, bx); pg8::gemm_phase<pg8::EpiIn, pg8::StaticOrder, true, true>(lds, g, S, E); }
            else {
                { pg8::Gemm g{HX, WIN, MXR, NIN, 1024}; pg8::StaticOrder S; S.init(MXR, NIN, G, bx); pg8::gemm_phase<pg8::EpiIn, pg8::StaticOrder, true, true>(lds, g, S, E); }
            }
        }
        GRID_SYNC();
        { FRESH_IDS();
          const int ngemm = upd ? 0 : 16;
          if (bx >= G - ngemm) { pg8::EpiIn E2{Zb, PQT, PQTC, MXR, 512, (bf16*)(ws + WS_QP), (bf16*)(ws + WS_KP), (bf16*)(ws + WS_VP), p.q_gain + layer * 64, p.k_gain + layer * 64, ropeT, QSCALE};
              pg8::Gemm g{HX + (size_t)MXR * 1024, WIN + (size_t)512 * 1024, MCR, 256, 1024}; pg8::StaticOrder S; S.init(MCR, 256, G, G - 1 - bx);
              pg8::gemm_phase<pg8::EpiIn, pg8::StaticOrder, true, true>(lds, g, S, E2); }
          else prep_phase(p, layer, lds, tid, wave, lane, bx, G - ngemm); }
        GRID_SYNC();
        { FRESH_IDS();
            for (int i = 0; i < (2048 + G - 1) / G; ++i) { const int pu = i * G + vcu; if (pu >= 2048) break;
                const int bg = pu >> 6, u = pu & 63, b = bg >> 1, gk = bg & 1, h = gk * 4 + (u >> 4), qb = u & 15;
                const size_t qrow = (size_t)b * SEQ + qb * 256;
                attn_body::attn_unit<8>(QPb + qrow * 512 + h * 64, KPb + (size_t)b * KVL * 128 + gk * 64, VPb + (size_t)b * KVL * 128 + gk * 64,
                                        (attn_body::bf16*)MXb + qrow * 1024 + h * 64, KVL / 64, (char*)lds_raw); }
            if (upd) for (int cu = vcu; cu < 128; cu += G) { const int b = cu >> 3, h = cu & 7, gk = h >> 2; const size_t qrow = (size_t)MXR + b * CTX;
                attn_body::attn_unit<8>(QPb + qrow * 512 + h * 64, KPb + (size_t)b * KVL * 128 + gk * 64, VPb + (size_t)b * KVL * 128 + gk * 64,
                                        (attn_body::bf16*)MXb + qrow * 1024 + h * 64, CTX / 64, (char*)lds_raw); }
            { pg8::Gemm g{(const bf16*)(ws + WS_TRIG), (const bf16*)(ws + WS_PQF), SEQ, 4096, SEQ}; pg8::StaticOrder S; S.init(SEQ, 4096, G, bx); pg8::EpiFour E{MXb, 0, SEQ, 1.0f / 512.0f};
              pg8::gemm_phase<pg8::EpiFour, pg8::StaticOrder, true, true>(lds, g, S, E); }
            if (upd) { pg8::Gemm g{(const bf16*)(ws + WS_TRIGC), (const bf16*)(ws + WS_PQFC), CTX, 4096, CTX}; pg8::StaticOrder S; S.init(CTX, 4096, G, G - 1 - bx); pg8::EpiFour E{MXb, MXR, CTX, 1.0f / 128.0f};
              pg8::gemm_phase<pg8::EpiFour, pg8::StaticOrder, true, true>(lds, g, S, E); }
        }
        GRID_SYNC();
        { FRESH_IDS(); const int M = upd ? MTR : MXR; pg8::Gemm g{MXb, WOUT, M, 1024, 1024}; pg8::StaticOrder S; S.init(M, 1024, G, bx); pg8::EpiRes E{layer == 0 ? p.x : (const float*)nullptr, p.ctx, XS, XS, (float*)nullptr, modl + 2 * 1024};
          pg8::gemm_phase<pg8::EpiRes, pg8::StaticOrder, true, true>(lds, g, S, E); }
        GRID_SYNC();
        { FRESH_IDS(); norm_phase_bf16(XS, upd ? MTR : MXR, p.g_ffn + layer * 1024, modl, 3, 4, HX, wave, lane); }
        GRID_SYNC();
        { FRESH_IDS(); const int M = upd ? MTR : MXR; pg8::Gemm g{HX, WGU, M, NGU, 1024}; pg8::StaticOrder S; S.init(M, NGU, G, bx); pg8::EpiSwiglu E{Hb};
          pg8::gemm_phase<pg8::EpiSwiglu, pg8::StaticOrder, true, true>(lds, g, S, E); }
        GRID_SYNC();
        { FRESH_IDS(); const int M = upd ? MTR : MXR; pg8::Gemm g{Hb, WDN, M, 1024, DFF}; pg8::StaticOrder S; S.init(M, 1024, G, bx); pg8::EpiRes E{(const float*)nullptr, (const float*)nullptr, XS, upd ? XS : (bf16*)nullptr, p.out, modl + 5 * 1024};
          pg8::gemm_phase<pg8::EpiRes, pg8::StaticOrder, true, true>(lds, g, S, E); }
        if (layer == 0) GRID_SYNC();
    }
}

extern "C" void kernel_launch(void* const* d_in, const int* in_sizes, int n_in, void* d_out, int out_size, void* d_ws, size_t ws_size, hipStream_t stream) {
    static int grid = 0;
    if (grid == 0) {
        if (n_in != 17 || ws_size < WS_END) { fprintf(stderr, "kernel_launch: unexpected n_in %d / ws %zu\n", n_in, ws_size); grid = -1; return; }
        int dev = 0, cus = 0, per_cu = 0;
        hipGetDevice(&dev); hipDeviceGetAttribute(&cus, hipDeviceAttributeMultiprocessorCount, dev);
        hipFuncSetAttribute((const void*)mk_fwd, hipFuncAttributeMaxDynamicSharedMemorySize, LDS_BYTES);
        hipOccupancyMaxActiveBlocksPerMultiprocessor(&per_cu, (const void*)mk_fwd, NTHR, LDS_BYTES);
        (void)hipGetLastError();
        if (per_cu < 1) per_cu = 1;
        grid = cus * per_cu;
    }
    if (grid < 0) return;
    if (hipMemsetAsync((char*)d_ws + WS_CTL, 0, CTL_BYTES, stream) != hipSuccess) { fprintf(stderr, "memset failed\n"); return; }
    P p{};
    const float** pp = (const float**)&p;
    for (int i = 0; i < 17; ++i) pp[i] = (const float*)d_in[i];
    p.out = (float*)d_out; p.ws = (unsigned char*)d_ws;
    void* args[] = {&p};
    hipError_t e = hipLaunchCooperativeKernel((const void*)mk_fwd, dim3(grid), dim3(NTHR), args, LDS_BYTES, stream);
    if (e != hipSuccess) fprintf(stderr, "cooperative launch failed: %s (grid %d)\n", hipGetErrorString(e), grid);
}
```

Measured before the change: 5.108 ms.

## Replace latent Fourier DFT GEMM with in-register 64x64 FFT

The 4096-point latent Fourier mix, previously a dense DFT matmul against a precomputed trig table, is now computed as a 64x64 four-step FFT in registers. It uses LDS transposes and twiddles computed on the fly, and the real output is written directly into the mix buffer. This removes the O(L^2) GEMM and the build of the 4096x4096 trig table, along with the matching preprocessing of the latent sequences. It also swaps shuffles for explicit ds_bpermute with hoisted lane ids and makes the barrier XCC id wave-uniform. The costs are heavy register pressure from 256 floats per lane, extra LDS use (the barrier and rope offsets move), and possible differences in numerical accuracy.

```diff
diff --git a/kernel.hip b/kernel.hip
--- a/kernel.hip
+++ b/kernel.hip
@@ -34,12 +34,14 @@
 
 __device__ __forceinline__ unsigned cvt_pk_bf16(float lo, float hi) { unsigned r; asm volatile("v_cvt_pk_bf16_f32 %0, %1, %2" : "=v"(r) : "v"(lo), "v"(hi)); return r; }
 typedef float f32x2 __attribute__((ext_vector_type(2)));
+__device__ __forceinline__ float shx_(float v, int o, int lane) { return __builtin_bit_cast(float, __builtin_amdgcn_ds_bpermute((lane ^ o) << 2, __builtin_bit_cast(int, v))); }
 constexpr int XROWS = 65536, CTXL = 256, SEQL = 4096, MODW = 6144;
 struct EpiIn {
     static constexpr bool PERM = true, AFTER_DRAIN = false;
     bf16_t* Z; bf16_t* PQt; bf16_t* PQtc; int row_off, col_off;
     bf16_t* QP; bf16_t* KP; bf16_t* VP; const float* qg; const float* kg; const PG8_LAS float* rope; float qscale;
     __device__ __forceinline__ void operator()(const f32x4 (&acc)[2][2][4][2], const Unit& u, int wr, int wc, int fr, int fq) const {
+        asm volatile("" : "+v"(fr), "+v"(fq));
         const int gr0 = row_off + u.pm * BM, ct = (col_off >> 8) + u.pn;
         if (ct < 3) {
             const bool isx = gr0 < XROWS, isv = (ct == 2) && (wc >= 2), isq = ct < 2;
@@ -69,7 +71,7 @@
                         for (int bj = 0; bj < 2; ++bj)
 #pragma unroll
                             for (int n = 0; n < 2; ++n) { const f32x4 v = acc[ai][bj][m][n]; ss += (v[0] * v[0] + v[1] * v[1]) + (v[2] * v[2] + v[3] * v[3]); }
-                        ss += __shfl_xor(ss, 16); ss += __shfl_xor(ss, 32);
+                        ss += shx_(ss, 16, fq * 16 + fr); ss += shx_(ss, 32, fq * 16 + fr);
                         const float rstd = 1.0f / sqrtf(ss * (1.0f / 64.0f) + 1e-6f);
 #pragma unroll
                         for (int bj = 0; bj < 2; ++bj) { f32x4 y[2];
@@ -79,7 +81,7 @@
 #pragma unroll
                             for (int n = 0; n < 2; ++n)
 #pragma unroll
-                                for (int j = 0; j < 4; ++j) pr[n][j] = __shfl_xor(y[n][j], 32);
+                                for (int j = 0; j < 4; ++j) pr[n][j] = shx_(y[n][j], 32, fq * 16 + fr);
                             if (isx) { const int pos = bj == 0 ? (t >> 6) : (t & 63); const PG8_LAS float* cp = rope + pos * 16 + f0;
 #pragma unroll
                                 for (int n = 0; n < 2; ++n) { const f32x4 c = *(const PG8_LAS f32x4*)(cp + 4 * n), s = *(const PG8_LAS f32x4*)(cp + 1024 + 4 * n);
@@ -124,6 +126,7 @@
     static constexpr bool PERM = true, AFTER_DRAIN = false;
     const float* bx; const float* bc; const bf16_t* bs; bf16_t* os; float* of; const float* gate;
     __device__ __forceinline__ void operator()(const f32x4 (&acc)[2][2][4][2], const Unit& u, int wr, int wc, int fr, int fq) const {
+        asm volatile("" : "+v"(fr), "+v"(fq));
         const bool isx = u.pm < 256;
         const float* gt = gate + (size_t)(isx ? (u.pm >> 4) : 16) * MODW;
         const int col0 = u.pn * BM + wc * 32 + 8 * fq;
@@ -152,6 +155,7 @@
     static constexpr bool PERM = true, AFTER_DRAIN = false;
     bf16_t* H;
     __device__ __forceinline__ void operator()(const f32x4 (&acc)[2][2][4][2], const Unit& u, int wr, int wc, int fr, int fq) const {
+        asm volatile("" : "+v"(fr), "+v"(fq));
         bf16_t* base = H + (size_t)(u.pm * BM + wr * 64 + fr) * 2816 + u.pn * HALF + wc * 32 + 8 * fq;
 #pragma unroll
         for (int ai = 0; ai < 2; ++ai)
@@ -170,6 +174,7 @@
     static constexpr bool PERM = true, AFTER_DRAIN = false;
     bf16_t* MX; int rowbase, L; float scale;
     __device__ __forceinline__ void operator()(const f32x4 (&acc)[2][2][4][2], const Unit& u, int wr, int wc, int fr, int fq) const {
+        asm volatile("" : "+v"(fr), "+v"(fq));
         bf16_t* base = MX + (size_t)(rowbase + u.pn * L + u.pm * BM + wr * 64 + fr) * 1024 + 768 + wc * 32 + 8 * fq;
 #pragma unroll
         for (int ai = 0; ai < 2; ++ai)
@@ -537,9 +542,9 @@
 __device__ __forceinline__ unsigned f2bf(float f) { unsigned u = __builtin_bit_cast(unsigned, f); return (u + 0x7fffu + ((u >> 16) & 1u)) >> 16; }
 __device__ __forceinline__ unsigned pk2(float lo, float hi) { return f2bf(lo) | (f2bf(hi) << 16); }
 __device__ __forceinline__ float bf2f(unsigned short h) { return __builtin_bit_cast(float, (unsigned)h << 16); }
-__device__ __forceinline__ float wave_sum(float v) {
-#pragma unroll
-    for (int o = 1; o < 64; o <<= 1) v += __shfl_xor(v, o);
+__device__ __forceinline__ float shx(float v, int o, int lane) { return __builtin_bit_cast(float, __builtin_amdgcn_ds_bpermute((lane ^ o) << 2, __builtin_bit_cast(int, v))); }
+__device__ __forceinline__ float wave_sum(float v, int lane) {
+    v += shx(v, 1, lane); v += shx(v, 2, lane); v += shx(v, 4, lane); v += shx(v, 8, lane); v += shx(v, 16, lane); v += shx(v, 32, lane);
     return v;
 }
 
@@ -630,13 +635,6 @@
 }
 __device__ __forceinline__ void p0_trig(const P& p, int tid) {
     const int gt = blockIdx.x * NTHR + tid, NGT = gridDim.x * NTHR;
-    bf16* T = (bf16*)(p.ws + WS_TRIG);
-    for (int it = gt; it < 4096 * 512; it += NGT) { const int k = it >> 9, c8 = (it & 511) * 8;
-        float v[8];
-#pragma unroll
-        for (int jj = 0; jj < 8; ++jj) { const int j = c8 + jj; const bool isS = j > 2048; const int l = isS ? j - 2048 : j; const float rev = (float)((k * l) & 4095) * (1.0f / 4096.0f); v[jj] = isS ? -__builtin_amdgcn_sinf(rev) : __builtin_amdgcn_cosf(rev); }
-        v4u w; w.x = pk2(v[0], v[1]); w.y = pk2(v[2], v[3]); w.z = pk2(v[4], v[5]); w.w = pk2(v[6], v[7]);
-        *(v4u*)(T + (size_t)k * 4096 + c8) = w; }
     bf16* TC = (bf16*)(p.ws + WS_TRIGC);
     for (int it = gt; it < 256 * 32; it += NGT) { const int k = it >> 5, c8 = (it & 31) * 8;
         float v[8];
@@ -662,7 +660,7 @@
             float s = 0.f;
 #pragma unroll
             for (int j = 0; j < 4; ++j) s += (v[e][j].x * v[e][j].x + v[e][j].y * v[e][j].y) + (v[e][j].z * v[e][j].z + v[e][j].w * v[e][j].w);
-            const float rstd = 1.0f / sqrtf(wave_sum(s) * (1.0f / 1024.0f) + 1e-6f);
+            const float rstd = 1.0f / sqrtf(wave_sum(s, lane) * (1.0f / 1024.0f) + 1e-6f);
 #pragma unroll
             for (int j = 0; j < 4; ++j) { const f32x4 scv = *(const f32x4*)(md + scale_chunk * 1024 + 256 * j + 4 * lane), shv = *(const f32x4*)(md + shift_chunk * 1024 + 256 * j + 4 * lane);
                 const f32x4 y = v[e][j] * rstd * gm[j] * (scv + 1.0f) + shv;
@@ -691,7 +689,7 @@
             float s = 0.f;
 #pragma unroll
             for (int j = 0; j < 4; ++j) s += (v[j].x * v[j].x + v[j].y * v[j].y) + (v[j].z * v[j].z + v[j].w * v[j].w);
-            const float rstd = 1.0f / sqrtf(wave_sum(s) * (1.0f / 1024.0f) + 1e-6f);
+            const float rstd = 1.0f / sqrtf(wave_sum(s, lane) * (1.0f / 1024.0f) + 1e-6f);
             unsigned o[8];
 #pragma unroll
             for (int j = 0; j < 4; ++j) { const f32x4 scv = *(const f32x4*)(md + scale_chunk * 1024 + 16 * lane + 4 * j), shv = *(const f32x4*)(md + shift_chunk * 1024 + 16 * lane + 4 * j);
@@ -738,7 +736,7 @@
     { LAS unsigned short* row = (LAS unsigned short*)(lds + wave * 16384);
       const bf16* PQT = (const bf16*)(p.ws + WS_PQT); const bf16* PQTC = (const bf16*)(p.ws + WS_PQTC); bf16* PQF = (bf16*)(p.ws + WS_PQF); bf16* PQFC = (bf16*)(p.ws + WS_PQFC);
       const int ntot = layer == 0 ? 8192 : 4096;
-      for (int it = gw; it < ntot; it += NGW) {
+      for (int it = 4096 + gw; it < ntot; it += NGW) {
         const bool isx = it < 4096; const int n = isx ? it : it - 4096, L = isx ? SEQ : CTX, H2 = L >> 1;
         const bf16* src = isx ? PQT + (size_t)n * 8192 : PQTC + (size_t)n * 512;
         bf16* dst = isx ? PQF + (size_t)n * 4096 : PQFC + (size_t)n * 256;
@@ -758,6 +756,68 @@
     __syncthreads();
 }
 
+__device__ __forceinline__ constexpr int bitrev6(int i) { return ((i & 1) << 5) | ((i & 2) << 3) | ((i & 4) << 1) | ((i & 8) >> 1) | ((i & 16) >> 3) | ((i & 32) >> 5); }
+template <int HALF> __device__ __forceinline__ void fft64_stage(float (&xr)[64], float (&xi)[64]) {
+constexpr float FC[32] = {1.000000000e+00f, 9.951847267e-01f, 9.807852804e-01f, 9.569403357e-01f, 9.238795325e-01f, 8.819212643e-01f, 8.314696123e-01f, 7.730104534e-01f, 7.071067812e-01f, 6.343932842e-01f, 5.555702330e-01f, 4.713967368e-01f, 3.826834324e-01f, 2.902846773e-01f, 1.950903220e-01f, 9.801714033e-02f, 6.123233996e-17f, -9.801714033e-02f, -1.950903220e-01f, -2.902846773e-01f, -3.826834324e-01f, -4.713967368e-01f, -5.555702330e-01f, -6.343932842e-01f, -7.071067812e-01f, -7.730104534e-01f, -8.314696123e-01f, -8.819212643e-01f, -9.238795325e-01f, -9.569403357e-01f, -9.807852804e-01f, -9.951847267e-01f};
+    constexpr float FS[32] = {0.000000000e+00f, 9.801714033e-02f, 1.950903220e-01f, 2.902846773e-01f, 3.826834324e-01f, 4.713967368e-01f, 5.555702330e-01f, 6.343932842e-01f, 7.071067812e-01f, 7.730104534e-01f, 8.314696123e-01f, 8.819212643e-01f, 9.238795325e-01f, 9.569403357e-01f, 9.807852804e-01f, 9.951847267e-01f, 1.000000000e+00f, 9.951847267e-01f, 9.807852804e-01f, 9.569403357e-01f, 9.238795325e-01f, 8.819212643e-01f, 8.314696123e-01f, 7.730104534e-01f, 7.071067812e-01f, 6.343932842e-01f, 5.555702330e-01f, 4.713967368e-01f, 3.826834324e-01f, 2.902846773e-01f, 1.950903220e-01f, 9.801714033e-02f};
+#pragma unroll
+    for (int b0 = 0; b0 < 64; b0 += 2 * HALF)
+#pragma unroll
+        for (int j = 0; j < HALF; ++j) { const int e = j * (32 / HALF), i0 = b0 + j, i1 = b0 + j + HALF;
+            const float ar = xr[i0], ai = xi[i0], br = xr[i1], bi = xi[i1];
+            xr[i0] = ar + br; xi[i0] = ai + bi;
+            const float dr = ar - br, di = ai - bi;
+            if (e == 0) { xr[i1] = dr; xi[i1] = di; }
+            else if (e == 16) { xr[i1] = di; xi[i1] = -dr; }
+            else { xr[i1] = dr * FC[e] + di * FS[e]; xi[i1] = di * FC[e] - dr * FS[e]; } }
+}
+__device__ __forceinline__ void fft64_dif(float (&xr)[64], float (&xi)[64]) {
+    fft64_stage<32>(xr, xi); __builtin_amdgcn_sched_barrier(0); fft64_stage<16>(xr, xi); __builtin_amdgcn_sched_barrier(0); fft64_stage<8>(xr, xi); __builtin_amdgcn_sched_barrier(0);
+    fft64_stage<4>(xr, xi); __builtin_amdgcn_sched_barrier(0); fft64_stage<2>(xr, xi); __builtin_amdgcn_sched_barrier(0); fft64_stage<1>(xr, xi); __builtin_amdgcn_sched_barrier(0);
+}
+__device__ __forceinline__ void fft_phase(const P& p, LAS unsigned char* lds, int tid, int wave, int lane, int cu, int ncu) {
+    const bf16* PQT = (const bf16*)(p.ws + WS_PQT); bf16* MX = (bf16*)(p.ws + WS_MX);
+    LAS unsigned short* row = (LAS unsigned short*)(lds + wave * 16640);
+    LAS float* T = (LAS float*)(lds + wave * 16640);
+    LAS unsigned short* OUT = (LAS unsigned short*)lds;
+    for (int it = cu; it < 512; it += ncu) {
+        const int bgi = it >> 3, db = it & 7, n = bgi * 64 + db * 8 + wave;
+        int lane_t = lane; asm volatile("" : "+v"(lane_t));
+        const bf16* src = PQT + (size_t)n * 8192;
+        for (int c = lane; c < 1024; c += 64) *(LAS v4u*)(row + c * 8) = *(const v4u*)(src + c * 8);
+        asm volatile("s_waitcnt vmcnt(0) lgkmcnt(0)" ::: "memory"); __builtin_amdgcn_sched_barrier(0);
+        float xr[64], xi[64];
+#pragma unroll
+        for (int r = 0; r < 64; ++r) { xr[r] = bf2f(row[64 * r + lane]); xi[r] = -bf2f(row[4096 + 64 * r + lane]); }
+        asm volatile("s_waitcnt lgkmcnt(0)" ::: "memory"); __builtin_amdgcn_sched_barrier(0);
+        fft64_dif(xr, xi);
+#pragma unroll
+        for (int r = 0; r < 64; ++r) { const int k1 = bitrev6(r); const float rev = (float)((k1 * lane_t) & 4095) * (1.0f / 4096.0f);
+            const float c = __builtin_amdgcn_cosf(rev), s = __builtin_amdgcn_sinf(rev);
+            const float tr = xr[r] * c + xi[r] * s, ti = xi[r] * c - xr[r] * s; T[k1 * 65 + lane] = tr; xi[r] = ti; }
+        float br[64], bi[64];
+        asm volatile("s_waitcnt lgkmcnt(0)" ::: "memory"); __builtin_amdgcn_sched_barrier(0);
+#pragma unroll
+        for (int r = 0; r < 64; ++r) br[r] = T[lane * 65 + r];
+        asm volatile("s_waitcnt lgkmcnt(0)" ::: "memory"); __builtin_amdgcn_sched_barrier(0);
+#pragma unroll
+        for (int r = 0; r < 64; ++r) { const int k1 = bitrev6(r); T[k1 * 65 + lane] = xi[r]; }
+        asm volatile("s_waitcnt lgkmcnt(0)" ::: "memory"); __builtin_amdgcn_sched_barrier(0);
+#pragma unroll
+        for (int r = 0; r < 64; ++r) bi[r] = T[lane * 65 + r];
+        asm volatile("s_waitcnt lgkmcnt(0)" ::: "memory"); __builtin_amdgcn_sched_barrier(0);
+        fft64_dif(br, bi);
+        __syncthreads();
+#pragma unroll
+        for (int r = 0; r < 64; ++r) { const int k2 = bitrev6(r); OUT[(lane + 64 * k2) * 8 + wave] = (unsigned short)f2bf(br[r] * (1.0f / 512.0f)); }
+        __syncthreads();
+        { const int b = bgi >> 2, g = bgi & 3;
+#pragma unroll
+          for (int i = 0; i < 8; ++i) { const int k = tid + 512 * i; const v4u v = *(const LAS v4u*)(OUT + k * 8);
+              *(v4u*)(MX + ((size_t)(b * SEQ + k)) * 1024 + 768 + g * 64 + db * 8) = v; } }
+        __syncthreads();
+    }
+}
 typedef __attribute__((address_space(1))) unsigned gu32;
 #define RLX_AGENT __ATOMIC_RELAXED, __HIP_MEMORY_SCOPE_AGENT
 #define XB_TMO      128
@@ -781,7 +841,7 @@
 };
 
 __device__ __forceinline__ XcdBarrier xcd_barrier_post(unsigned* bar, volatile LAS unsigned* st) {
-    XcdBarrier b; b.bar = bar; b.x = xb_xcc_id(); b.st = st;
+    XcdBarrier b; b.bar = bar; b.x = (unsigned)__builtin_amdgcn_readfirstlane((int)xb_xcc_id()); b.st = st;
     if (threadIdx.x == 0) (void)xb_add(&bar[XB_XCNT(b.x)], 1u);
     return b;
 }
@@ -803,11 +863,11 @@
     asm volatile("s_waitcnt vmcnt(0)" ::: "memory");
     __syncthreads();
     if (threadIdx.x == 0) {
-        unsigned* bar = b.bar;
+        unsigned* bar = b.bar; unsigned bx_ = b.x; asm volatile("" : "+s"(bx_));
         __builtin_amdgcn_s_waitcnt(0);
         unsigned nloc = b.st[0], nx = b.st[1];
-        if (nloc == 0u) { xcd_barrier_complete(bar, b.x, nloc, nx); b.st[0] = nloc; b.st[1] = nx; }
-        const unsigned old = xb_add(&bar[XB_XSUB(b.x)], 1u);
+        if (nloc == 0u) { xcd_barrier_complete(bar, bx_, nloc, nx); b.st[0] = nloc; b.st[1] = nx; }
+        const unsigned old = xb_add(&bar[XB_XSUB(bx_)], 1u);
         const unsigned gen = old / nloc;
         if (old + 1u == (gen + 1u) * nloc) {
             __builtin_amdgcn_fence(__ATOMIC_RELEASE, "agent");
@@ -817,10 +877,10 @@
             if (og + 1u == (tg + 1u) * nx) xb_add(&bar[XB_TOPGEN], 1u);
             else XB_SPIN(xb_ld(&bar[XB_TOPGEN]) == tg, bar);
             __builtin_amdgcn_fence(__ATOMIC_ACQUIRE, "agent");
-            xb_add(&bar[XB_XGEN(b.x)], 1u);
+            xb_add(&bar[XB_XGEN(bx_)], 1u);
             asm volatile("s_waitcnt vmcnt(0)" ::: "memory");
         } else {
-            XB_SPIN(xb_ld(&bar[XB_XGEN(b.x)]) == gen, bar);
+            XB_SPIN(xb_ld(&bar[XB_XGEN(bx_)]) == gen, bar);
             __builtin_amdgcn_fence(__ATOMIC_ACQUIRE, "agent");
             asm volatile("s_waitcnt vmcnt(0)" ::: "memory");
         }
@@ -833,7 +893,7 @@
     LAS unsigned char* lds = (LAS unsigned char*)lds_raw;
     cg::grid_group grid = cg::this_grid();
     if (p.ws == nullptr) grid.sync();
-    volatile LAS unsigned* bst = (volatile LAS unsigned*)(lds + 131072 + 64);
+    volatile LAS unsigned* bst = (volatile LAS unsigned*)(lds + 138240);
     if (threadIdx.x < 2) bst[threadIdx.x] = 0u;
     __syncthreads();
     const XcdBarrier xbar = xcd_barrier_post((unsigned*)(p.ws + WS_CTL), bst);
@@ -847,7 +907,7 @@
     bf16* PQT = (bf16*)(ws + WS_PQT); bf16* PQTC = (bf16*)(ws + WS_PQTC); bf16* XS = (bf16*)(ws + WS_XS);
     const attn_body::bf16* QPb = (const attn_body::bf16*)(ws + WS_QP); const attn_body::bf16* KPb = (const attn_body::bf16*)(ws + WS_KP); const attn_body::bf16* VPb = (const attn_body::bf16*)(ws + WS_VP);
 
-    LAS float* ropeT = (LAS float*)(lds + 131072 + 1024);
+    LAS float* ropeT = (LAS float*)(lds + 139264);
     for (int i = threadIdx.x; i < 1024; i += NTHR) { const int pos = i >> 4, f = i & 15; const float fr = expf(-(float)f * (1.0f / 16.0f) * 9.210340371976184f); const float a = (float)pos * fr; float rev = a * 0.15915494309189535f; rev -= floorf(rev);
         ropeT[i] = __builtin_amdgcn_cosf(rev); ropeT[1024 + i] = __builtin_amdgcn_sinf(rev); }
     __syncthreads();
@@ -893,8 +953,7 @@
             if (upd) for (int cu = vcu; cu < 128; cu += G) { const int b = cu >> 3, h = cu & 7, gk = h >> 2; const size_t qrow = (size_t)MXR + b * CTX;
                 attn_body::attn_unit<8>(QPb + qrow * 512 + h * 64, KPb + (size_t)b * KVL * 128 + gk * 64, VPb + (size_t)b * KVL * 128 + gk * 64,
                                         (attn_body::bf16*)MXb + qrow * 1024 + h * 64, CTX / 64, (char*)lds_raw); }
-            { pg8::Gemm g{(const bf16*)(ws + WS_TRIG), (const bf16*)(ws + WS_PQF), SEQ, 4096, SEQ}; pg8::StaticOrder S; S.init(SEQ, 4096, G, bx); pg8::EpiFour E{MXb, 0, SEQ, 1.0f / 512.0f};
-              pg8::gemm_phase<pg8::EpiFour, pg8::StaticOrder, true, true>(lds, g, S, E); }
+            fft_phase(p, lds, tid, wave, lane, bx, G);
             if (upd) { pg8::Gemm g{(const bf16*)(ws + WS_TRIGC), (const bf16*)(ws + WS_PQFC), CTX, 4096, CTX}; pg8::StaticOrder S; S.init(CTX, 4096, G, G - 1 - bx); pg8::EpiFour E{MXb, MXR, CTX, 1.0f / 128.0f};
               pg8::gemm_phase<pg8::EpiFour, pg8::StaticOrder, true, true>(lds, g, S, E); }
         }
```

Measured after the change: 4.966 ms. -2.8%, faster.
